# Kernel optimization log

Measured on AMD Instinct MI355X. Metric: run time of the kernel, lower is better.

Reference implementation:

```python
"""Hybrid autoregressive decoder trunk: 4 residual layers, all mixers causal.

Even layers: pre-RMSNorm -> one combined input projection whose columns are split
between token mixer A (chunked causal gMLP spatial gating, 8 channel groups) and
token mixer B (LongNet-style mixture of dilated sliding-window attentions, 8 heads,
QK-norm, NoPE) -> concat -> one output projection -> residual.
Odd layers: pre-RMSNorm -> token mixer C (chunked gated linear attention, GLA) ->
residual.
Every layer: pre-RMSNorm -> gated MLP with causal depthwise conv (width 3) on the
gate branch -> residual.

Input  x: (BATCH, SEQ, D_MODEL) float32 plus per-layer parameters.
Output   : (BATCH, SEQ, D_MODEL).
"""
import jax, jax.numpy as jnp
from jax import lax

D_MODEL = 1024
BATCH = 4
SEQ = 4096
DEPTH = 4

A_GROUPS = 8
A_GROUP_DIM = 64
A_WIDTH = A_GROUPS * A_GROUP_DIM
A_CHUNK = 128
B_HEADS = 8
B_HEAD_DIM = 64
B_WIDTH = B_HEADS * B_HEAD_DIM
B_BRANCHES = ((128, 1), (512, 4), (2048, 16))
B_BLOCK = 128
C_HEADS = 4
C_DK = 128
C_DV = 256
C_GATE_RANK = 16
C_TAU = 16.0
C_CHUNK = 64
D_FF = 2816
CONV_W = 3

EPS = 1e-6
NEG = -1e30
N_EVEN = (DEPTH + 1) // 2
N_ODD = DEPTH // 2
EVEN_IN = 2 * A_WIDTH + 3 * B_WIDTH
ODD_IN = 2 * C_HEADS * C_DK + 2 * C_HEADS * C_DV + C_GATE_RANK


def rms_norm(x, g):
    xf = x.astype(jnp.float32)
    return xf * lax.rsqrt(jnp.mean(xf * xf, -1, keepdims=True) + EPS) * g.astype(jnp.float32)


def layer_norm(x, g, b):
    xf = x.astype(jnp.float32)
    mu = jnp.mean(xf, -1, keepdims=True)
    xc = xf - mu
    return xc * lax.rsqrt(jnp.mean(xc * xc, -1, keepdims=True) + EPS) * g + b


def causal_dwconv(h, w, b):
    S = h.shape[1]
    hp = jnp.pad(h, ((0, 0), (CONV_W - 1, 0), (0, 0)))
    out = b
    for k in range(CONV_W):
        out = out + hp[:, k:k + S] * w[k]
    return out


def chunked_gmlp(u, v, ln_g, ln_b, w_s, b_s):
    Bn, S, _ = u.shape
    nc = S // A_CHUNK
    vn = layer_norm(v, ln_g, ln_b).reshape(Bn, nc, A_CHUNK, A_GROUPS, A_GROUP_DIM)
    causal = jnp.tril(jnp.ones((A_CHUNK, A_CHUNK), dtype=bool))
    ws = jnp.where(causal[None], w_s.astype(jnp.float32), 0.0)
    mixed = jnp.einsum('gts,bnsgc->bntgc', ws, vn) + b_s.astype(jnp.float32).T[:, :, None]
    return u.astype(jnp.float32) * mixed.reshape(Bn, S, A_WIDTH)


def dilated_branch(q, k, v, window, dilation):
    """q, k, v: (B, H, S, hd) float32. Query t attends to t, t-d, ..., t-window.
    Keys are gathered by stride: positions m*d + r form residue subsequences, on
    which the pattern is a causal band of width window//d, evaluated in 128-blocks
    (current + previous block). Returns normalised output and log-denominator."""
    Bn, H, S, hd = q.shape
    span = dilation * B_BLOCK
    Sp = -(-S // span) * span
    M = Sp // dilation
    nb = M // B_BLOCK
    n_back = window // dilation

    def to_blocks(t):
        t = jnp.pad(t, ((0, 0), (0, 0), (0, Sp - S), (0, 0)))
        t = t.reshape(Bn, H, M, dilation, hd)
        t = jnp.moveaxis(t, 3, 2)
        return t.reshape(Bn, H, dilation, nb, B_BLOCK, hd)

    def band(t):
        tp = jnp.pad(t, ((0, 0), (0, 0), (0, 0), (1, 0), (0, 0), (0, 0)))
        return jnp.concatenate([tp[:, :, :, :-1], tp[:, :, :, 1:]], axis=4)

    qb = to_blocks(q)
    kk = band(to_blocks(k))
    vv = band(to_blocks(v))

    i = jnp.arange(B_BLOCK)[:, None]
    j = jnp.arange(2 * B_BLOCK)[None, :]
    dist = B_BLOCK + i - j
    in_band = (dist >= 0) & (dist <= n_back)
    valid = in_band[None] & ((jnp.arange(nb) > 0)[:, None, None] | (j >= B_BLOCK)[None])

    s = jnp.einsum('bhrnic,bhrnjc->bhrnij', qb, kk) * (hd ** -0.5)
    s = jnp.where(valid, s, NEG)
    m = jnp.max(s, -1, keepdims=True)
    p = jnp.exp(s - m)
    den = jnp.sum(p, -1)
    o = jnp.einsum('bhrnij,bhrnjc->bhrnic', p, vv) / den[..., None]
    lse = m[..., 0] + jnp.log(den)

    def from_blocks(t):
        tail = t.shape[5:]
        t = t.reshape((Bn, H, dilation, M) + tail)
        t = jnp.moveaxis(t, 2, 3).reshape((Bn, H, Sp) + tail)
        return t[:, :, :S]

    return from_blocks(o), from_blocks(lse)


def even_mixer(h, w_in, a_ln_g, a_ln_b, a_ws, a_bs, q_g, k_g, w_out):
    Bn, S, _ = h.shape
    z = h @ w_in
    u, v, q, k, vb = jnp.split(
        z, [A_WIDTH, 2 * A_WIDTH, 2 * A_WIDTH + B_WIDTH, 2 * A_WIDTH + 2 * B_WIDTH], axis=-1)
    a_out = chunked_gmlp(jax.nn.gelu(u, approximate=False), jax.nn.gelu(v, approximate=False),
                         a_ln_g, a_ln_b, a_ws, a_bs)

    def heads(t):
        return t.reshape(Bn, S, B_HEADS, B_HEAD_DIM).transpose(0, 2, 1, 3)

    qh = rms_norm(heads(q), q_g)
    kh = rms_norm(heads(k), k_g)
    vh = heads(vb).astype(jnp.float32)
    outs, lses = [], []
    for window, dilation in B_BRANCHES:
        o_r, l_r = dilated_branch(qh, kh, vh, window, dilation)
        outs.append(o_r)
        lses.append(l_r)
    wts = jax.nn.softmax(jnp.stack(lses), axis=0)
    o = jnp.einsum('rbhs,rbhsc->bhsc', wts, jnp.stack(outs))
    b_out = o.transpose(0, 2, 1, 3).reshape(Bn, S, B_WIDTH)
    return jnp.concatenate([a_out, b_out], axis=-1).astype(h.dtype) @ w_out


def gla_chunked(q, k, v, log_a):
    Bn, H, S, dk = q.shape
    dv = v.shape[-1]
    nc = S // C_CHUNK

    def rs(t):
        return t.reshape(Bn, H, nc, C_CHUNK, t.shape[-1])

    q, k, v, log_a = rs(q), rs(k), rs(v), rs(log_a)
    b = jnp.cumsum(log_a, axis=3)
    b_last = b[:, :, :, -1:]
    q_t = q * jnp.exp(b)
    k_t = k * jnp.exp(-b)
    k_s = k * jnp.exp(b_last - b)
    causal = jnp.tril(jnp.ones((C_CHUNK, C_CHUNK), dtype=bool))
    attn = jnp.where(causal, jnp.einsum('bhnik,bhnjk->bhnij', q_t, k_t), 0.0)
    o_intra = jnp.einsum('bhnij,bhnjv->bhniv', attn, v)
    kv = jnp.einsum('bhnjk,bhnjv->bhnkv', k_s, v)
    decay = jnp.exp(b_last[:, :, :, 0])

    def step(state, inp):
        kv_n, d_n = inp
        return d_n[..., None] * state + kv_n, state

    init = jnp.zeros((Bn, H, dk, dv), jnp.float32)
    _, states = lax.scan(step, init, (jnp.moveaxis(kv, 2, 0), jnp.moveaxis(decay, 2, 0)))
    states = jnp.moveaxis(states, 0, 2)
    o_inter = jnp.einsum('bhnik,bhnkv->bhniv', q_t, states)
    return (o_intra + o_inter).reshape(Bn, H, S, dv)


def gla_mixer(h, w_in, w_a2, b_a, head_g, w_out):
    Bn, S, _ = h.shape
    hk, hv = C_HEADS * C_DK, C_HEADS * C_DV
    z = h @ w_in
    q, k, v, r, ga = jnp.split(z, [hk, 2 * hk, 2 * hk + hv, 2 * hk + 2 * hv], axis=-1)

    def heads(t, dh):
        return t.reshape(Bn, S, C_HEADS, dh).transpose(0, 2, 1, 3).astype(jnp.float32)

    log_a = jax.nn.log_sigmoid((ga @ w_a2 + b_a).astype(jnp.float32)) / C_TAU
    o = gla_chunked(heads(q, C_DK) * (C_DK ** -0.5), heads(k, C_DK), heads(v, C_DV),
                    heads(log_a, C_DK))
    o = rms_norm(o, head_g)
    o = o.transpose(0, 2, 1, 3).reshape(Bn, S, hv) * jax.nn.silu(r.astype(jnp.float32))
    return o.astype(h.dtype) @ w_out


def conv_ffn(h, w_gate, w_up, conv_w, conv_b, w_down):
    g = causal_dwconv(h @ w_gate, conv_w, conv_b)
    return (jax.nn.silu(g) * (h @ w_up)) @ w_down


def setup_inputs(seed: int = 0) -> dict:
    key = jax.random.key(seed)
    ks = iter(jax.random.split(key, 32))

    def nrm(shape, scale):
        return jax.random.normal(next(ks), shape, jnp.float32) * scale

    res = (2 * DEPTH) ** -0.5
    return {
        "x": nrm((BATCH, SEQ, D_MODEL), 1.0),
        "norm_mix_g": 1.0 + nrm((DEPTH, D_MODEL), 0.1),
        "norm_ffn_g": 1.0 + nrm((DEPTH, D_MODEL), 0.1),
        "ev_w_in": nrm((N_EVEN, D_MODEL, EVEN_IN), D_MODEL ** -0.5),
        "ev_a_ln_g": 1.0 + nrm((N_EVEN, A_WIDTH), 0.1),
        "ev_a_ln_b": nrm((N_EVEN, A_WIDTH), 0.02),
        "ev_a_ws": nrm((N_EVEN, A_GROUPS, A_CHUNK, A_CHUNK), A_CHUNK ** -0.5),
        "ev_a_bs": 1.0 + nrm((N_EVEN, A_GROUPS, A_CHUNK), 0.1),
        "ev_q_g": 1.0 + nrm((N_EVEN, B_HEAD_DIM), 0.1),
        "ev_k_g": 1.0 + nrm((N_EVEN, B_HEAD_DIM), 0.1),
        "ev_w_out": nrm((N_EVEN, A_WIDTH + B_WIDTH, D_MODEL), (A_WIDTH + B_WIDTH) ** -0.5 * res),
        "od_w_in": nrm((N_ODD, D_MODEL, ODD_IN), D_MODEL ** -0.5),
        "od_w_a2": nrm((N_ODD, C_GATE_RANK, C_HEADS * C_DK), C_GATE_RANK ** -0.5),
        "od_b_a": nrm((N_ODD, C_HEADS * C_DK), 0.5),
        "od_head_g": 1.0 + nrm((N_ODD, C_DV), 0.1),
        "od_w_out": nrm((N_ODD, C_HEADS * C_DV, D_MODEL), (C_HEADS * C_DV) ** -0.5 * res),
        "ffn_w_gate": nrm((DEPTH, D_MODEL, D_FF), D_MODEL ** -0.5),
        "ffn_w_up": nrm((DEPTH, D_MODEL, D_FF), D_MODEL ** -0.5),
        "ffn_conv_w": nrm((DEPTH, CONV_W, D_FF), CONV_W ** -0.5),
        "ffn_conv_b": nrm((DEPTH, D_FF), 0.02),
        "ffn_w_down": nrm((DEPTH, D_FF, D_MODEL), D_FF ** -0.5 * res),
    }


def reference(x, norm_mix_g, norm_ffn_g,
              ev_w_in, ev_a_ln_g, ev_a_ln_b, ev_a_ws, ev_a_bs, ev_q_g, ev_k_g, ev_w_out,
              od_w_in, od_w_a2, od_b_a, od_head_g, od_w_out,
              ffn_w_gate, ffn_w_up, ffn_conv_w, ffn_conv_b, ffn_w_down):
    for layer in range(DEPTH):
        h = rms_norm(x, norm_mix_g[layer]).astype(x.dtype)
        if layer % 2 == 0:
            e = layer // 2
            mix = even_mixer(h, ev_w_in[e], ev_a_ln_g[e], ev_a_ln_b[e], ev_a_ws[e], ev_a_bs[e],
                             ev_q_g[e], ev_k_g[e], ev_w_out[e])
        else:
            o = layer // 2
            mix = gla_mixer(h, od_w_in[o], od_w_a2[o], od_b_a[o], od_head_g[o], od_w_out[o])
        x = x + mix.astype(x.dtype)
        h = rms_norm(x, norm_ffn_g[layer]).astype(x.dtype)
        x = x + conv_ffn(h, ffn_w_gate[layer], ffn_w_up[layer], ffn_conv_w[layer],
                         ffn_conv_b[layer], ffn_w_down[layer]).astype(x.dtype)
    return x
```

## Files before the change

### kernel.hip

```cpp
#include <hip/hip_runtime.h>
#include <cstdio>
#include <cstdint>

#define LAS __attribute__((address_space(3)))
#define GAS __attribute__((address_space(1)))
typedef unsigned short bf16_t;
typedef short bf16x8 __attribute__((ext_vector_type(8)));
typedef float f32x4 __attribute__((ext_vector_type(4)));
typedef float f32x2 __attribute__((ext_vector_type(2)));
typedef unsigned u32x4 __attribute__((ext_vector_type(4)));
typedef unsigned u32x2 __attribute__((ext_vector_type(2)));

constexpr int D = 1024, BATCH = 4, SEQ = 4096, M = BATCH * SEQ, DEPTH = 4;
constexpr int EV_N = 2560, OD_N = 3072, OD_NSRC = 3088, FF = 2816, GU_N = 2 * FF;
constexpr float EPS = 1e-6f;

constexpr size_t MiB = 1u << 20;
constexpr size_t WS_CTL = 0, CTL_ZERO_BYTES = 1 * MiB;
constexpr size_t WS_RSQ = 1 * MiB;
constexpr size_t WS_LNP = 2 * MiB;
constexpr size_t WS_GA = 3 * MiB;
constexpr size_t WS_HALO = 4 * MiB;
constexpr size_t WS_FIXP = 6 * MiB;
constexpr size_t WS_FIXU = 8 * MiB;
constexpr size_t WS_SMALLW = 10 * MiB;
constexpr size_t WS_WMIX = 12 * MiB;
constexpr size_t OFF_EVIN = 0, OFF_EVOUT = 10 * MiB, OFF_ODIN = 14 * MiB, OFF_ODOUT = 26 * MiB;
constexpr size_t WS_WFFN = 42 * MiB;
constexpr size_t OFF_WDOWN = 11 * MiB;
constexpr size_t WS_XB = 60 * MiB;
constexpr size_t WS_Z = 92 * MiB;
constexpr size_t WS_AUX = 188 * MiB;
constexpr size_t WS_END = 252 * MiB;
constexpr int CW_BAR = 4096;

constexpr int NWAVES = 8;
constexpr int RSTD_OFF_ = 131072 + 5120, PAR_OFF_ = 131072 + 13312;
__device__ __forceinline__ unsigned f2bf(float f) { unsigned u = __builtin_bit_cast(unsigned, f); return (u + 0x7fffu + ((u >> 16) & 1u)) >> 16; }
__device__ __forceinline__ unsigned pk2(float lo, float hi) { return f2bf(lo) | (f2bf(hi) << 16); }
__device__ __forceinline__ float bf2f(unsigned short h) { return __builtin_bit_cast(float, (unsigned)h << 16); }
typedef __bf16 bf2_t __attribute__((ext_vector_type(2)));
__device__ __forceinline__ unsigned cvt_pk_bf16(float lo, float hi) { const bf2_t r = __builtin_convertvector((f32x2){lo, hi}, bf2_t); return __builtin_bit_cast(unsigned, r); }
__device__ __forceinline__ float silu_f(float x) { return x * __builtin_amdgcn_rcpf(1.0f + __expf(-x)); }
__device__ __forceinline__ f32x2 gelu_pk(f32x2 v) {
    const f32x2 av = __builtin_elementwise_abs(v), d = av * 0.2316418882f + 1.0f;
    f32x2 t; t.x = __builtin_amdgcn_rcpf(d.x); t.y = __builtin_amdgcn_rcpf(d.y);
    f32x2 q = t * 0.5307027145f + (-0.7265760135f); q = q * t + 0.7107068705f; q = q * t + (-0.142248368f); q = q * t + 0.127414796f; q = q * t;
    const f32x2 s = (v * v) * (-0.72134752044f);
    f32x2 e; e.x = __builtin_amdgcn_exp2f(s.x); e.y = __builtin_amdgcn_exp2f(s.y);
    const f32x2 m = v * (q * e), r = v - m;
    f32x2 o; o.x = v.x < 0.f ? m.x : r.x; o.y = v.y < 0.f ? m.y : r.y; return o;
}
__device__ __forceinline__ f32x4 gelu4(f32x4 v) { f32x2 a = gelu_pk((f32x2){v[0], v[1]}), b = gelu_pk((f32x2){v[2], v[3]}); return (f32x4){a.x, a.y, b.x, b.y}; }
__device__ __forceinline__ float sum4(f32x4 v) { return (v[0] + v[1]) + (v[2] + v[3]); }
__device__ __forceinline__ float dot4(f32x4 v) { return (v[0] * v[0] + v[1] * v[1]) + (v[2] * v[2] + v[3] * v[3]); }
__device__ __forceinline__ u32x4 pack8(f32x4 a, f32x4 b) { u32x4 w; w.x = cvt_pk_bf16(a[0], a[1]); w.y = cvt_pk_bf16(a[2], a[3]); w.z = cvt_pk_bf16(b[0], b[1]); w.w = cvt_pk_bf16(b[2], b[3]); return w; }

namespace pg8 {
constexpr int BM = 256, BK = 64, HALF = 128, HTB = HALF * BK * 2, STAGE_BYTES = 8 * HTB, NXCD = 8, WGM = 8;
__host__ __device__ __forceinline__ int lds_byte(int r, int c) { const int st = (r >> 4) * 2 + (c >> 5), rr = r & 15, cc = c & 31, ob = rr * 64 + cc * 2; return st * 1024 + (ob ^ (((ob >> 9) & 1) << 5)); }
__host__ __device__ __forceinline__ void stage_rc(int b, int& R, int& C) { const int st = b / 1024, sb = b % 1024, swz = sb ^ (((sb >> 9) & 1) << 5); R = (st >> 1) * 16 + swz / 64; C = (st & 1) * 32 + (swz % 64) / 2; }
__host__ __device__ __forceinline__ int perm32(int rho) { const int n = rho >> 4, i = rho & 15; return 8 * (i >> 2) + 4 * n + (i & 3); }
struct Unit { int pm, pn, ui; };
struct Gemm { const bf16_t* A; const bf16_t* Bt; int M, N, K, lda; };
struct StaticOrder {
    int nM, nN, nwg, G, c;
    __device__ void init(int M_, int N_, int G_, int c_) { nM = M_ / BM; nN = N_ / BM; nwg = nM * nN; G = G_; c = c_; }
    __device__ bool next(int i, Unit& u) const {
        const long L = (long)i * G + c; if (L >= nwg) return false;
        int wgid = (int)L; { const int q = nwg / NXCD, r = nwg % NXCD, xcd = wgid % NXCD, off = wgid / NXCD; wgid = (xcd < r ? xcd * (q + 1) : r * (q + 1) + (xcd - r) * q) + off; }
        const int nig = WGM * nN, gid = wgid / nig, fm = gid * WGM, gsz = (nM - fm) < WGM ? (nM - fm) : WGM;
        u.pm = fm + ((wgid % nig) % gsz); u.pn = (wgid % nig) / gsz; u.ui = i; return true;
    }
};
template <class Epi>
__device__ __forceinline__ void gemm_phase(LAS unsigned char* lds, const Gemm g, const StaticOrder& S, const Epi& E, const int tid) {
    const int wid = __builtin_amdgcn_readfirstlane(tid >> 6), lane = tid & 63, wr = wid >> 2, wc = wid & 3, fr = lane & 15, fq = lane >> 4;
    const int K = g.K, nt = K / BK, lda = g.lda;
    unsigned voffA[2], voffB[2];
#pragma unroll
    for (int i = 0; i < 2; ++i) { int R, C; stage_rc(tid * 16 + i * 8192, R, C); const int Rb = (R & ~31) + perm32(R & 31);
        voffA[i] = (unsigned)(R * lda + C) * 2u; voffB[i] = (unsigned)(Rb * K + C) * 2u; }
    const size_t kstep = (size_t)(BK * 2);
    const size_t hstepA = (size_t)HALF * lda * 2, hstepB = (size_t)HALF * K * 2;
    const size_t tstepA = 2 * hstepA, tstepB = 2 * hstepB;
    const unsigned ldsw = (unsigned)wid * 1024u;
    const int aoff = lds_byte(wr * 64 + fr, fq * 8), boff = lds_byte(wc * 32 + fr, fq * 8);
#define PG8_SA(b, h) (((b) * 2 + (h)) * HTB)
#define PG8_SB(b, h) ((4 + (b) * 2 + (h)) * HTB)
#define PG8_STAGE(bufoff, gbase, voff) do { _Pragma("unroll") for (int _i = 0; _i < 2; ++_i) \
        __builtin_amdgcn_global_load_lds((const unsigned*)((const char*)(gbase) + (voff)[_i]), (LAS unsigned*)(lds + (bufoff) + ldsw + _i * 8192), 16, 0, 0); } while (0)
#define PG8_LDA(dst, b, h) do { _Pragma("unroll") for (int m = 0; m < 4; ++m) _Pragma("unroll") for (int k = 0; k < 2; ++k) dst[m][k] = *(const LAS bf16x8*)(lds + PG8_SA(b, h) + aoff + m * 2048 + k * 1024); } while (0)
#define PG8_LDB(dst, b, h) do { _Pragma("unroll") for (int n = 0; n < 2; ++n) _Pragma("unroll") for (int k = 0; k < 2; ++k) dst[n][k] = *(const LAS bf16x8*)(lds + PG8_SB(b, h) + boff + n * 2048 + k * 1024); } while (0)
#define PG8_MMA(ai, bj, At, Bt) do { __builtin_amdgcn_s_setprio(1); _Pragma("unroll") for (int m = 0; m < 4; ++m) _Pragma("unroll") for (int n = 0; n < 2; ++n) _Pragma("unroll") for (int k = 0; k < 2; ++k) \
        acc[ai][bj][m][n] = __builtin_amdgcn_mfma_f32_16x16x32_bf16(Bt[n][k], At[m][k], acc[ai][bj][m][n], 0, 0, 0); __builtin_amdgcn_s_setprio(0); } while (0)
#define PG8_WAIT_V(n) asm volatile("s_waitcnt vmcnt(" #n ")" ::: "memory")
#define PG8_WAIT_L(n) asm volatile("s_waitcnt lgkmcnt(" #n ")" ::: "memory")
#define PG8_BAR __builtin_amdgcn_s_barrier()
#define PG8_SCHED __builtin_amdgcn_sched_barrier(0)
    Unit cur, nxt; int ui = 0;
    if (!S.next(0, cur)) return;
    f32x4 acc[2][2][4][2];
#pragma unroll
    for (int a = 0; a < 2; ++a)
#pragma unroll
        for (int b = 0; b < 2; ++b)
#pragma unroll
            for (int m = 0; m < 4; ++m)
#pragma unroll
                for (int n = 0; n < 2; ++n) acc[a][b][m][n] = (f32x4){0.f, 0.f, 0.f, 0.f};
    bf16x8 At[4][2], B0[2][2], B1[2][2];
    const char* cA = (const char*)g.A + (size_t)cur.pm * tstepA; const char* cB = (const char*)g.Bt + (size_t)cur.pn * tstepB;
    PG8_STAGE(PG8_SB(0, 0), cB, voffB); PG8_STAGE(PG8_SB(0, 1), cB + hstepB, voffB); PG8_STAGE(PG8_SA(0, 0), cA, voffA); PG8_STAGE(PG8_SA(0, 1), cA + hstepA, voffA);
    if (wr == 1) PG8_BAR;
    PG8_WAIT_V(2); PG8_BAR;
    PG8_STAGE(PG8_SB(1, 0), cB + kstep, voffB); PG8_STAGE(PG8_SA(1, 0), cA + kstep, voffA); PG8_STAGE(PG8_SB(1, 1), cB + hstepB + kstep, voffB);
    PG8_WAIT_V(6); PG8_BAR;
    for (;;) {
        const bool has_next = S.next(ui + 1, nxt);
        const char* nA = has_next ? (const char*)g.A + (size_t)nxt.pm * tstepA : cA; const char* nB = has_next ? (const char*)g.Bt + (size_t)nxt.pn * tstepB : cB;
        for (int t = 0; t < nt; t += 2) {
            const bool last = (t == nt - 2);
            const char* a1 = cA + (size_t)(t + 1) * kstep;
            const char* a2 = last ? nA : cA + (size_t)(t + 2) * kstep; const char* b2 = last ? nB : cB + (size_t)(t + 2) * kstep;
            const char* a3 = a2 + kstep; const char* b3 = b2 + kstep;
            PG8_LDB(B0, 0, 0); PG8_LDB(B1, 0, 1); PG8_SCHED; PG8_LDA(At, 0, 0); PG8_STAGE(PG8_SA(1, 1), a1 + hstepA, voffA);
            PG8_WAIT_V(8); PG8_WAIT_L(0); PG8_BAR; PG8_MMA(0, 0, At, B0); PG8_MMA(0, 1, At, B1); PG8_BAR; PG8_SCHED;
            PG8_LDA(At, 0, 1); PG8_STAGE(PG8_SB(0, 0), b2, voffB); PG8_STAGE(PG8_SB(0, 1), b2 + hstepB, voffB); PG8_STAGE(PG8_SA(0, 0), a2, voffA);
            PG8_WAIT_V(8); PG8_WAIT_L(0); PG8_BAR; PG8_MMA(1, 0, At, B0); PG8_MMA(1, 1, At, B1); PG8_BAR; PG8_SCHED;
            PG8_LDB(B0, 1, 0); PG8_LDB(B1, 1, 1); PG8_SCHED; PG8_LDA(At, 1, 0); PG8_STAGE(PG8_SA(0, 1), a2 + hstepA, voffA);
            PG8_WAIT_V(8); PG8_WAIT_L(0); PG8_BAR; PG8_MMA(0, 0, At, B0); PG8_MMA(0, 1, At, B1); PG8_BAR; PG8_SCHED;
            PG8_LDA(At, 1, 1); PG8_STAGE(PG8_SB(1, 0), b3, voffB); PG8_STAGE(PG8_SB(1, 1), b3 + hstepB, voffB); PG8_STAGE(PG8_SA(1, 0), a3, voffA);
            PG8_WAIT_V(8); PG8_WAIT_L(0); PG8_BAR; PG8_MMA(1, 0, At, B0); PG8_MMA(1, 1, At, B1); PG8_BAR; PG8_SCHED;
        }
        if (wr == 0) PG8_BAR;
        E(acc, cur, wr, wc, fr, fq);
        if (!has_next) break;
#pragma unroll
        for (int a = 0; a < 2; ++a)
#pragma unroll
            for (int b = 0; b < 2; ++b)
#pragma unroll
                for (int m = 0; m < 4; ++m)
#pragma unroll
                    for (int n = 0; n < 2; ++n) acc[a][b][m][n] = (f32x4){0.f, 0.f, 0.f, 0.f};
        cur = nxt; cA = nA; cB = nB; ++ui;
        if (wr == 1) PG8_BAR;
    }
    PG8_WAIT_V(0);
    PG8_BAR;
#undef PG8_SA
#undef PG8_SB
#undef PG8_STAGE
#undef PG8_LDA
#undef PG8_LDB
#undef PG8_MMA
#undef PG8_WAIT_V
#undef PG8_WAIT_L
#undef PG8_BAR
#undef PG8_SCHED
}
}
using pg8::Unit;

__device__ __forceinline__ void row_rstd(const LAS float* rstd, int lrow, float (&rs)[2][4]) {
#pragma unroll
    for (int ai = 0; ai < 2; ++ai)
#pragma unroll
        for (int m = 0; m < 4; ++m) rs[ai][m] = rstd[lrow + ai * 128 + m * 16];
}
__device__ __forceinline__ void stage_rstd(LAS unsigned char* lds, const GAS float* rsq, const int tid, const int extra) {
    LAS float* out = (LAS float*)(lds + RSTD_OFF_);
    const size_t r0 = (size_t)2048 * (blockIdx.x & 7);
    f32x4 p[4][4];
#pragma unroll
    for (int j = 0; j < 4; ++j)
#pragma unroll
        for (int q = 0; q < 4; ++q) p[j][q] = *(const GAS f32x4*)(rsq + (r0 + tid + 512 * j) * 16 + 4 * q);
#pragma unroll
    for (int j = 0; j < 4; ++j) out[tid + 512 * j] = rsqrtf(((sum4(p[j][0]) + sum4(p[j][1])) + (sum4(p[j][2]) + sum4(p[j][3]))) * (1.0f / 1024.0f) + EPS);
    (void)extra;
}

struct EpiEvenIn {
    GAS bf16_t* Z; const LAS float* rstd; GAS float* lnp; const LAS float* qkg;
    __device__ __forceinline__ void operator()(const f32x4 (&acc)[2][2][4][2], const Unit& u, int wr, int wc, int fr, int fq) const {
        asm volatile("" : "+v"(fr), "+v"(fq));
        const int rowb = u.pm * 256 + wr * 64 + fr, kind = u.pn >> 1;
        float rs[2][4]; row_rstd(rstd, (u.pm & 7) * 256 + wr * 64 + fr, rs);
        if (kind == 1 || kind == 3) {
            const LAS float* g = qkg + ((kind == 1) ? 0 : 64);
            f32x4 gv[2][2];
#pragma unroll
            for (int bj = 0; bj < 2; ++bj)
#pragma unroll
                for (int n = 0; n < 2; ++n) gv[bj][n] = *(const LAS f32x4*)(g + 32 * bj + 8 * fq + 4 * n);
#pragma unroll
            for (int ai = 0; ai < 2; ++ai)
#pragma unroll
                for (int m = 0; m < 4; ++m) {
                    float ss = 0.f;
#pragma unroll
                    for (int bj = 0; bj < 2; ++bj)
#pragma unroll
                        for (int n = 0; n < 2; ++n) ss += dot4(acc[ai][bj][m][n]);
                    ss += __shfl_xor(ss, 16); ss += __shfl_xor(ss, 32);
                    const float r = rs[ai][m], rh = rsqrtf(ss * r * r * (1.0f / 64.0f) + EPS) * r;
                    GAS bf16_t* rowp = Z + (size_t)(rowb + ai * 128 + m * 16) * EV_N + u.pn * 256 + 64 * wc + 8 * fq;
#pragma unroll
                    for (int bj = 0; bj < 2; ++bj) *(GAS u32x4*)(rowp + 32 * bj) = pack8(acc[ai][bj][m][0] * rh * gv[bj][0], acc[ai][bj][m][1] * rh * gv[bj][1]);
                }
        } else {
#pragma unroll
            for (int ai = 0; ai < 2; ++ai)
#pragma unroll
                for (int m = 0; m < 4; ++m) {
                    const float r = rs[ai][m]; const int row = rowb + ai * 128 + m * 16;
                    GAS bf16_t* rowp = Z + (size_t)row * EV_N + u.pn * 256 + 32 * wc + 8 * fq;
                    float s1 = 0.f, s2 = 0.f;
#pragma unroll
                    for (int bj = 0; bj < 2; ++bj) {
                        f32x4 v0 = acc[ai][bj][m][0] * r, v1 = acc[ai][bj][m][1] * r;
                        if (kind != 4) { v0 = gelu4(v0); v1 = gelu4(v1); }
                        if (kind == 2) { s1 += sum4(v0) + sum4(v1); s2 += dot4(v0) + dot4(v1); }
                        *(GAS u32x4*)(rowp + 128 * bj) = pack8(v0, v1);
                    }
                    if (kind == 2) {
                        s1 += __shfl_xor(s1, 16); s1 += __shfl_xor(s1, 32); s2 += __shfl_xor(s2, 16); s2 += __shfl_xor(s2, 32);
                        if (fq == 0) *(GAS f32x2*)(lnp + ((size_t)row * 8 + (u.pn & 1) * 4 + wc) * 2) = (f32x2){s1, s2};
                    }
                }
        }
    }
};

struct EpiOddIn {
    GAS bf16_t* Z; const LAS float* rstd;
    __device__ __forceinline__ void operator()(const f32x4 (&acc)[2][2][4][2], const Unit& u, int wr, int wc, int fr, int fq) const {
        asm volatile("" : "+v"(fr), "+v"(fq));
        const int rowb = u.pm * 256 + wr * 64 + fr;
        float rs[2][4]; row_rstd(rstd, (u.pm & 7) * 256 + wr * 64 + fr, rs);
        const float sc = (u.pn < 2) ? 0.08838834764831845f : 1.0f; const bool act = (u.pn >= 8);
#pragma unroll
        for (int ai = 0; ai < 2; ++ai)
#pragma unroll
            for (int m = 0; m < 4; ++m) {
                const float r = rs[ai][m] * sc;
                GAS bf16_t* rowp = Z + (size_t)(rowb + ai * 128 + m * 16) * OD_N + u.pn * 256 + 32 * wc + 8 * fq;
#pragma unroll
                for (int bj = 0; bj < 2; ++bj) {
                    f32x4 v0 = acc[ai][bj][m][0] * r, v1 = acc[ai][bj][m][1] * r;
                    if (act) {
#pragma unroll
                        for (int e = 0; e < 4; ++e) { v0[e] = silu_f(v0[e]); v1[e] = silu_f(v1[e]); }
                    }
                    *(GAS u32x4*)(rowp + 128 * bj) = pack8(v0, v1);
                }
            }
    }
};

struct EpiRes {
    const GAS float* xin; GAS float* xout; GAS bf16_t* xb; GAS float* rsq;
    __device__ __forceinline__ void operator()(const f32x4 (&acc)[2][2][4][2], const Unit& u, int wr, int wc, int fr, int fq) const {
        asm volatile("" : "+v"(fr), "+v"(fq));
        const int rowb = u.pm * 256 + wr * 64 + fr;
#pragma unroll
        for (int ai = 0; ai < 2; ++ai)
#pragma unroll
            for (int m = 0; m < 4; ++m) {
                const int row = rowb + ai * 128 + m * 16; const size_t off = (size_t)row * D + u.pn * 256 + 32 * wc + 8 * fq;
                float ss = 0.f;
#pragma unroll
                for (int bj = 0; bj < 2; ++bj) {
                    const f32x4 o0 = *(const GAS f32x4*)(xin + off + 128 * bj) + acc[ai][bj][m][0], o1 = *(const GAS f32x4*)(xin + off + 128 * bj + 4) + acc[ai][bj][m][1];
                    *(GAS f32x4*)(xout + off + 128 * bj) = o0; *(GAS f32x4*)(xout + off + 128 * bj + 4) = o1;
                    *(GAS u32x4*)(xb + off + 128 * bj) = pack8(o0, o1);
                    ss += dot4(o0) + dot4(o1);
                }
                ss += __shfl_xor(ss, 16); ss += __shfl_xor(ss, 32);
                if (fq == 0) rsq[(size_t)row * 16 + u.pn * 4 + wc] = ss;
            }
    }
};

#define DPP_MOV(old, src, ctrl, bc) __builtin_bit_cast(float, __builtin_amdgcn_update_dpp(__builtin_bit_cast(int, (float)(old)), __builtin_bit_cast(int, (float)(src)), (ctrl), 0xf, 0xf, (bc)))

struct EpiF1 {
    GAS bf16_t* H; const LAS float* rstd; const LAS float* par; GAS float* halo; GAS float* fixp; GAS float* fixu; LAS float* ldsx;
    __device__ __forceinline__ void operator()(const f32x4 (&acc)[2][2][4][2], const Unit& u, int wr, int wc, int fr, int fq) const {
        asm volatile("" : "+v"(fr), "+v"(fq));
        const int rowb = u.pm * 256 + wr * 64 + fr, ch0 = u.pn * 128 + 32 * wc + 8 * fq, lc = 32 * wc + 8 * fq;
        float rs[2][4]; row_rstd(rstd, (u.pm & 7) * 256 + wr * 64 + fr, rs);
        f32x4 w0[2], w1[2], w2[2], bb[2];
        const LAS float* pp = par + u.ui * 512 + lc;
#pragma unroll
        for (int n = 0; n < 2; ++n) { w0[n] = *(const LAS f32x4*)(pp + 4 * n); w1[n] = *(const LAS f32x4*)(pp + 128 + 4 * n); w2[n] = *(const LAS f32x4*)(pp + 256 + 4 * n); bb[n] = *(const LAS f32x4*)(pp + 384 + 4 * n); }
        if (fr >= 14) {
#pragma unroll
            for (int ai = 0; ai < 2; ++ai)
#pragma unroll
                for (int n = 0; n < 2; ++n) {
                    const f32x4 gvl = acc[ai][0][3][n] * rs[ai][3];
                    *(LAS f32x4*)(ldsx + ((ai * 2 + wr) * 2 + (fr - 14)) * 128 + lc + 4 * n) = gvl;
                    if (ai == 1 && wr == 1) *(GAS f32x4*)(halo + ((size_t)u.pm * 2 + (fr - 14)) * FF + ch0 + 4 * n) = gvl;
                }
        }
        asm volatile("s_waitcnt lgkmcnt(0)" ::: "memory"); __builtin_amdgcn_s_barrier(); asm volatile("" ::: "memory");
        const bool fix = (u.pm & 15) != 0;
#pragma unroll
        for (int ai = 0; ai < 2; ++ai) {
            const int blk = ai * 2 + wr;
            f32x4 pv[2];
#pragma unroll
            for (int n = 0; n < 2; ++n) {
                pv[n] = (f32x4){0.f, 0.f, 0.f, 0.f};
                if (blk > 0 && fr >= 14) pv[n] = *(const LAS f32x4*)(ldsx + ((blk - 1) * 2 + (fr - 14)) * 128 + lc + 4 * n);
            }
#pragma unroll
            for (int m = 0; m < 4; ++m) {
                const float r = rs[ai][m]; const int row = rowb + ai * 128 + m * 16;
                f32x4 hv[2], pre[2], upv[2], cur[2];
#pragma unroll
                for (int n = 0; n < 2; ++n) {
                    cur[n] = acc[ai][0][m][n] * r; upv[n] = acc[ai][1][m][n] * r;
#pragma unroll
                    for (int e = 0; e < 4; ++e) {
                        const float c = cur[n][e], p = pv[n][e];
                        const float t1 = DPP_MOV(0.f, p, 0x10F, true);
                        const float g1 = DPP_MOV(t1, c, 0x111, false);
                        const float t2 = DPP_MOV(0.f, p, 0x10E, true);
                        const float g2 = DPP_MOV(t2, c, 0x112, false);
                        const float pr = bb[n][e] + w2[n][e] * c + w1[n][e] * g1 + w0[n][e] * g2;
                        pre[n][e] = pr; hv[n][e] = silu_f(pr) * upv[n][e];
                    }
                }
                *(GAS u32x4*)(H + (size_t)row * FF + ch0) = pack8(hv[0], hv[1]);
                if (fix && blk == 0 && m == 0 && fr < 2) {
#pragma unroll
                    for (int n = 0; n < 2; ++n) { *(GAS f32x4*)(fixp + ((size_t)u.pm * 2 + fr) * FF + ch0 + 4 * n) = pre[n]; *(GAS f32x4*)(fixu + ((size_t)u.pm * 2 + fr) * FF + ch0 + 4 * n) = upv[n]; }
                }
                pv[0] = cur[0]; pv[1] = cur[1];
            }
        }
    }
};

#define XB_TMO      128
#define XB_XCNT(j)  (256  + 64 * (j))
#define XB_XSUB(j)  (1280 + 64 * (j))
#define XB_XGEN(j)  (2304 + 64 * (j))
#define XB_TOP      3328
#define XB_TOPGEN   3392
#define XCD_BAR_WORDS 3456
#define XB_SPIN_CAP (1u << 18)
__device__ __forceinline__ unsigned xb_ld(unsigned* p)              { return __hip_atomic_load(p, __ATOMIC_RELAXED, __HIP_MEMORY_SCOPE_AGENT); }
__device__ __forceinline__ unsigned xb_add(unsigned* p, unsigned v) { return __hip_atomic_fetch_add(p, v, __ATOMIC_RELAXED, __HIP_MEMORY_SCOPE_AGENT); }
__device__ __forceinline__ unsigned xb_xcc_id() { return (unsigned)__builtin_amdgcn_s_getreg((3 << 11) | 20) & 0xFu; }
#define XB_SPIN(cond, bar) do { unsigned _sp = 0; while (cond) { __builtin_amdgcn_s_sleep(1); \
    if ((++_sp & 255u) == 0u) { if (xb_ld(&(bar)[XB_TMO])) break; if (_sp > XB_SPIN_CAP) { atomicAdd(&(bar)[XB_TMO], 1u); break; } } } } while (0)
struct XcdBarrier { unsigned* bar; unsigned x; volatile LAS unsigned* st; };
__device__ __forceinline__ XcdBarrier xcd_barrier_post(unsigned* bar, volatile LAS unsigned* st) {
    XcdBarrier b; b.bar = bar; b.x = xb_xcc_id(); b.st = st;
    if (threadIdx.x == 0) (void)xb_add(&bar[XB_XCNT(b.x)], 1u);
    return b;
}
__device__ __forceinline__ void xcd_barrier_complete(unsigned* bar, unsigned x, unsigned& nloc, unsigned& nx) {
    const unsigned G = gridDim.x * gridDim.y * gridDim.z;
    unsigned sum, cnt, mine, sp = 0u;
    for (;;) {
        sum = 0u; cnt = 0u; mine = 0u;
#pragma unroll
        for (unsigned j = 0; j < 16; ++j) { const unsigned c = xb_ld(&bar[XB_XCNT(j)]); sum += c; cnt += (c > 0u) ? 1u : 0u; mine = (j == x) ? c : mine; }
        if (sum == G) break;
        __builtin_amdgcn_s_sleep(1);
        if ((++sp & 255u) == 0u) { if (xb_ld(&bar[XB_TMO])) break; if (sp > XB_SPIN_CAP) { atomicAdd(&bar[XB_TMO], 1u); break; } }
    }
    nloc = mine > 0u ? mine : 1u; nx = cnt > 0u ? cnt : 1u;
}
__device__ __forceinline__ void xcd_barrier(const XcdBarrier& b) {
    asm volatile("s_waitcnt vmcnt(0)" ::: "memory");
    __syncthreads();
    if (threadIdx.x == 0) {
        unsigned* bar = b.bar;
        __builtin_amdgcn_s_waitcnt(0);
        unsigned nloc = b.st[0], nx = b.st[1];
        if (nloc == 0u) { xcd_barrier_complete(bar, b.x, nloc, nx); b.st[0] = nloc; b.st[1] = nx; }
        const unsigned old = xb_add(&bar[XB_XSUB(b.x)], 1u);
        const unsigned gen = old / nloc;
        if (old + 1u == (gen + 1u) * nloc) {
            __builtin_amdgcn_fence(__ATOMIC_RELEASE, "agent");
            asm volatile("s_waitcnt vmcnt(0)" ::: "memory");
            const unsigned og = xb_add(&bar[XB_TOP], 1u);
            const unsigned tg = og / nx;
            if (og + 1u == (tg + 1u) * nx) xb_add(&bar[XB_TOPGEN], 1u);
            else XB_SPIN(xb_ld(&bar[XB_TOPGEN]) == tg, bar);
            __builtin_amdgcn_fence(__ATOMIC_ACQUIRE, "agent");
            xb_add(&bar[XB_XGEN(b.x)], 1u);
            asm volatile("s_waitcnt vmcnt(0)" ::: "memory");
        } else {
            XB_SPIN(xb_ld(&bar[XB_XGEN(b.x)]) == gen, bar);
            __builtin_amdgcn_fence(__ATOMIC_ACQUIRE, "agent");
            asm volatile("s_waitcnt vmcnt(0)" ::: "memory");
        }
    }
    __syncthreads();
}

__device__ __forceinline__ int conv_srccol(const int map, const int nd, bool& second) {
    const int nb = nd >> 5, r = nd & 31; second = false;
    if (map == 1) {
        const int pn = nb >> 3, j = nb & 7, bj = j >> 2, wc = j & 3, kind = pn >> 1, zc = 256 * pn + 64 * wc + 32 * bj;
        if (kind == 1) return 1024 + (zc - 512) + r;
        if (kind == 2) return 512 + (nd - 1024);
        if (kind == 3) return zc + r;
        return nd;
    } else if (map == 2) {
        const int pn = nb >> 3, j = nb & 7; second = (j >> 2) != 0;
        return 128 * pn + 32 * (j & 3) + r;
    }
    return nd;
}
constexpr int CV_STR = 65;
__device__ __forceinline__ void conv_block_item(LAS unsigned char* lds, const GAS float* W, const GAS float* W2, const int ldw, const int K, const int Ndst, const GAS float* gk, GAS bf16_t* WT, const int map, const int item, const int tid) {
    const int nblk = Ndst >> 7, kb = item / nblk, nb = item % nblk, k0 = kb << 7, n0 = nb << 7;
    const int l32 = tid & 31, rg = tid >> 5;
    bool second; const int sc = conv_srccol(map, n0 + 4 * l32, second);
    const GAS float* src = (second ? W2 : W) + (size_t)(k0 + 8 * rg) * ldw + sc;
    f32x4 v[8];
#pragma unroll
    for (int i = 0; i < 8; ++i) v[i] = *(const GAS f32x4*)(src + (size_t)i * ldw);
    if (gk) {
        const f32x4 g0 = *(const GAS f32x4*)(gk + k0 + 8 * rg), g1 = *(const GAS f32x4*)(gk + k0 + 8 * rg + 4);
#pragma unroll
        for (int i = 0; i < 4; ++i) { v[i] = v[i] * g0[i]; v[4 + i] = v[4 + i] * g1[i]; }
    }
    LAS unsigned* T = (LAS unsigned*)lds;
#pragma unroll
    for (int i = 0; i < 4; ++i)
#pragma unroll
        for (int e = 0; e < 4; ++e) T[(4 * l32 + e) * CV_STR + 4 * rg + i] = cvt_pk_bf16(v[2 * i][e], v[2 * i + 1][e]);
    __syncthreads();
    const int c = tid & 15;
#pragma unroll
    for (int p = 0; p < 4; ++p) {
        const int n = (tid >> 4) + 32 * p; const LAS unsigned* r = T + n * CV_STR + 4 * c;
        u32x4 o; o.x = r[0]; o.y = r[1]; o.z = r[2]; o.w = r[3];
        *(GAS u32x4*)(WT + (size_t)(n0 + n) * K + k0 + 8 * c) = o;
    }
    __syncthreads();
}

__device__ __forceinline__ void ph_gmlp_simple(LAS unsigned char* lds, bf16_t* Z, const float* LNP, const float* ln_g, const float* ln_b, const float* wsp, const float* bsp, int tid, int G) {
    LAS float* vn = (LAS float*)lds;
    for (int item = blockIdx.x; item < (M / 128) * 8; item += G) {
        const int chunk = item >> 3, g = item & 7, m0 = chunk * 128;
        for (int idx = tid; idx < 128 * 64; idx += NWAVES * 64) {
            const int s = idx >> 6, c = idx & 63; const size_t row = m0 + s;
            float s1 = 0.f, s2 = 0.f;
            for (int k = 0; k < 8; ++k) { s1 += LNP[(row * 8 + k) * 2]; s2 += LNP[(row * 8 + k) * 2 + 1]; }
            const float mean = s1 * (1.f / 512.f), var = s2 * (1.f / 512.f) - mean * mean, rstd = rsqrtf(var + EPS);
            const float gv = bf2f(Z[row * EV_N + 1024 + 64 * g + c]);
            vn[idx] = (gv - mean) * rstd * ln_g[64 * g + c] + ln_b[64 * g + c];
        }
        __syncthreads();
        for (int idx = tid; idx < 128 * 64; idx += NWAVES * 64) {
            const int t = idx >> 6, c = idx & 63; const size_t row = m0 + t;
            float a = bsp[g * 128 + t];
            const float* wr = wsp + ((size_t)g * 128 + t) * 128;
            for (int s2 = 0; s2 <= t; ++s2) a += wr[s2] * vn[s2 * 64 + c];
            const float gu = bf2f(Z[row * EV_N + 64 * g + c]);
            Z[row * EV_N + 64 * g + c] = (bf16_t)f2bf(gu * a);
        }
        __syncthreads();
    }
}
__device__ __forceinline__ void ph_attn_simple(bf16_t* Z, int gw, int NGW, int lane) {
    for (int wv = gw; wv < M * 8; wv += NGW) {
        const int m = wv >> 3, h = wv & 7, t = m & (SEQ - 1), mb = m - t;
        const float q = bf2f(Z[(size_t)m * EV_N + 512 + 64 * h + lane]);
        float ms[3], ls[3], os[3];
#pragma unroll
        for (int r = 0; r < 3; ++r) {
            const int dil = (r == 0) ? 1 : (r == 1) ? 4 : 16;
            float mx = -1e30f, l = 0.f, o = 0.f;
            for (int j = 0; j <= 128; ++j) {
                const int tk = t - j * dil; if (tk < 0) break;
                const size_t kr = (size_t)(mb + tk) * EV_N;
                float sc = q * bf2f(Z[kr + 1536 + 64 * h + lane]);
#pragma unroll
                for (int o2 = 1; o2 < 64; o2 <<= 1) sc += __shfl_xor(sc, o2);
                const float mn = fmaxf(mx, sc), al = __expf(mx - mn), p = __expf(sc - mn);
                l = l * al + p; o = o * al + p * bf2f(Z[kr + 2048 + 64 * h + lane]); mx = mn;
            }
            ms[r] = mx; ls[r] = l; os[r] = o / l;
        }
        const float l0 = ms[0] + __logf(ls[0]), l1 = ms[1] + __logf(ls[1]), l2 = ms[2] + __logf(ls[2]);
        const float mm = fmaxf(l0, fmaxf(l1, l2)), e0 = __expf(l0 - mm), e1 = __expf(l1 - mm), e2 = __expf(l2 - mm), inv = 1.f / (e0 + e1 + e2);
        Z[(size_t)m * EV_N + 512 + 64 * h + lane] = (bf16_t)f2bf((e0 * os[0] + e1 * os[1] + e2 * os[2]) * inv);
    }
}
__device__ __forceinline__ void ph_ga_simple(const float* X, const float* RSQ, const float* gmix, const float* w_in, float* GA, int gw, int NGW, int lane) {
    for (int m = gw; m < M; m += NGW) {
        float acc[16];
#pragma unroll
        for (int j = 0; j < 16; ++j) acc[j] = 0.f;
        for (int i = 0; i < 16; ++i) {
            const int k = i * 64 + lane; const float xv = X[(size_t)m * D + k] * gmix[k];
            const f32x4* wr = (const f32x4*)(w_in + (size_t)k * OD_NSRC + 3072);
#pragma unroll
            for (int j4 = 0; j4 < 4; ++j4) { const f32x4 w = wr[j4]; acc[4 * j4] += xv * w[0]; acc[4 * j4 + 1] += xv * w[1]; acc[4 * j4 + 2] += xv * w[2]; acc[4 * j4 + 3] += xv * w[3]; }
        }
        float s = 0.f;
        for (int j = 0; j < 16; ++j) s += RSQ[(size_t)m * 16 + j];
        const float rstd = rsqrtf(s * (1.f / 1024.f) + EPS);
#pragma unroll
        for (int j = 0; j < 16; ++j) {
            float v = acc[j];
#pragma unroll
            for (int o = 1; o < 64; o <<= 1) v += __shfl_xor(v, o);
            if (lane == j) GA[(size_t)m * 16 + j] = v * rstd;
        }
    }
}
__device__ __forceinline__ void ph_gla_simple(LAS unsigned char* lds, const bf16_t* Z, const float* GA, const float* w_a2, const float* b_a, float* ORAW, int tid, int G) {
    LAS float* sa = (LAS float*)lds; LAS float* sk = sa + 256; LAS float* sq = sk + 256;
    for (int item = blockIdx.x; item < 16; item += G) {
        const int b = item >> 2, h = item & 3, v = tid;
        float S[128];
#pragma unroll
        for (int k = 0; k < 128; ++k) S[k] = 0.f;
        float wa[16]; float ba = 0.f;
#pragma unroll
        for (int j = 0; j < 16; ++j) wa[j] = 0.f;
        if (v < 128) {
#pragma unroll
            for (int j = 0; j < 16; ++j) wa[j] = w_a2[j * 512 + h * 128 + v];
            ba = b_a[h * 128 + v]; }
        for (int t = 0; t < SEQ; ++t) {
            const size_t m = (size_t)b * SEQ + t; const int buf = (t & 1) * 128;
            if (v < 128) {
                float xg = ba;
#pragma unroll
                for (int j = 0; j < 16; ++j) xg += GA[m * 16 + j] * wa[j];
                const float ls = fminf(xg, 0.f) - log1pf(__expf(-fabsf(xg)));
                sa[buf + v] = __expf(ls * (1.f / 16.f));
                sk[buf + v] = bf2f(Z[m * OD_N + 512 + 128 * h + v]);
                sq[buf + v] = bf2f(Z[m * OD_N + 128 * h + v]);
            }
            __syncthreads();
            if (v < 256) {
                const float vv = bf2f(Z[m * OD_N + 1024 + 256 * h + v]);
                float o = 0.f;
#pragma unroll
                for (int k = 0; k < 128; ++k) { S[k] = sa[buf + k] * S[k] + sk[buf + k] * vv; o += sq[buf + k] * S[k]; }
                ORAW[m * 1024 + 256 * h + v] = o;
            }
        }
        __syncthreads();
    }
}
__device__ __forceinline__ void ph_gla_post_simple(bf16_t* Z, const float* ORAW, const float* head_g, int gw, int NGW, int lane) {
    for (int wv = gw; wv < M * 4; wv += NGW) {
        const int m = wv >> 2, h = wv & 3;
        const f32x4 o = *(const f32x4*)(ORAW + (size_t)m * 1024 + 256 * h + 4 * lane);
        float ss = dot4(o);
#pragma unroll
        for (int k = 1; k < 64; k <<= 1) ss += __shfl_xor(ss, k);
        const float rstd = rsqrtf(ss * (1.f / 256.f) + EPS);
        const f32x4 hg = *(const f32x4*)(head_g + 4 * lane);
        bf16_t* sr = Z + (size_t)m * OD_N + 2048 + 256 * h + 4 * lane;
        bf16_t* dst = Z + (size_t)m * OD_N + 1024 + 256 * h + 4 * lane;
        u32x2 w; w.x = pk2(o[0] * rstd * hg[0] * bf2f(sr[0]), o[1] * rstd * hg[1] * bf2f(sr[1])); w.y = pk2(o[2] * rstd * hg[2] * bf2f(sr[2]), o[3] * rstd * hg[3] * bf2f(sr[3]));
        *(u32x2*)dst = w;
    }
}


typedef short s16x4 __attribute__((ext_vector_type(4)));
__device__ __forceinline__ bf16x8 tr_pair(const LAS unsigned char* p0, const LAS unsigned char* p1) {
    const s16x4 lo = __builtin_amdgcn_ds_read_tr16_b64_v4i16((LAS s16x4*)p0), hi = __builtin_amdgcn_ds_read_tr16_b64_v4i16((LAS s16x4*)p1);
    return __builtin_shufflevector(lo, hi, 0, 1, 2, 3, 4, 5, 6, 7);
}
constexpr int AT_KSTR = 144, AT_VSTR = 160, AT_VOFF = 256 * AT_KSTR;
struct AttnPre { u32x4 k[4], v[4]; bf16x8 q0, q1; };
__device__ __forceinline__ void attn_load(const GAS bf16_t* Z, const int dlog, const int idx, const int tid, AttnPre& P) {
    const int lane = tid & 63, w = tid >> 6, fr = lane & 15, g = lane >> 4;
    const int nbl = 5 - dlog, bh = idx >> 5, b = bh >> 3, h = bh & 7, rn = idx & 31, r = rn >> nbl, n = rn & ((1 << nbl) - 1);
    const size_t mb = (size_t)b * SEQ;
#pragma unroll
    for (int pass = 0; pass < 4; ++pass) {
        const int row = pass * 64 + (tid >> 3), ch = tid & 7, tok = (((128 * (n - 1) + row)) << dlog) + r;
        P.k[pass] = (u32x4){0u, 0u, 0u, 0u}; P.v[pass] = (u32x4){0u, 0u, 0u, 0u};
        if (tok >= 0) { const GAS bf16_t* src = Z + (mb + tok) * EV_N + 64 * h + 8 * ch; P.k[pass] = *(const GAS u32x4*)(src + 1536); P.v[pass] = *(const GAS u32x4*)(src + 2048); }
    }
    const int tq = ((128 * n + 16 * w + fr) << dlog) + r;
    const GAS bf16_t* qp = Z + (mb + tq) * EV_N + 512 + 64 * h;
    P.q0 = *(const GAS bf16x8*)(qp + 8 * g); P.q1 = *(const GAS bf16x8*)(qp + 32 + 8 * g);
}
template <bool FINAL>
__device__ __forceinline__ void attn_run(LAS unsigned char* lds, GAS bf16_t* Z, const int dlog, const int idx0, const int count, const int stride, GAS bf16_t* Pout, GAS float* Lout,
                                         const GAS bf16_t* P1, const GAS bf16_t* P2, const GAS float* L1, const GAS float* L2, const int tid) {
    constexpr bool final = FINAL;
    const int lane = tid & 63, w = __builtin_amdgcn_readfirstlane(tid >> 6), fr = lane & 15, g = lane >> 4;
    AttnPre P;
    if (count > 0) attn_load(Z, dlog, idx0, tid, P);
    for (int it_ = 0; it_ < count; ++it_) {
    const int idx = idx0 + it_ * stride;
    const int nbl = 5 - dlog, bh = idx >> 5, b = bh >> 3, h = bh & 7, rn = idx & 31, r = rn >> nbl, n = rn & ((1 << nbl) - 1);
    const size_t mb = (size_t)b * SEQ;
#pragma unroll
    for (int pass = 0; pass < 4; ++pass) {
        const int row = pass * 64 + (tid >> 3), ch = tid & 7;
        *(LAS u32x4*)(lds + row * AT_KSTR + 16 * ch) = P.k[pass];
        *(LAS u32x4*)(lds + AT_VOFF + row * AT_VSTR + 16 * ch) = P.v[pass];
    }
    const bf16x8 q0 = P.q0, q1 = P.q1;
    const int tq = ((128 * n + 16 * w + fr) << dlog) + r;
    __syncthreads();
    if (it_ + 1 < count) attn_load(Z, dlog, idx + stride, tid, P);
    f32x4 st[9];
#pragma unroll
    for (int kt = 0; kt < 9; ++kt) {
        const LAS unsigned char* kr = lds + (16 * w + 16 * kt + fr) * AT_KSTR + 16 * g;
        const bf16x8 a0 = *(const LAS bf16x8*)kr, a1 = *(const LAS bf16x8*)(kr + 64);
        f32x4 c = (f32x4){0.f, 0.f, 0.f, 0.f};
        c = __builtin_amdgcn_mfma_f32_16x16x32_bf16(a0, q0, c, 0, 0, 0);
        c = __builtin_amdgcn_mfma_f32_16x16x32_bf16(a1, q1, c, 0, 0, 0);
        st[kt] = c;
    }
    float mx = -1e30f;
#pragma unroll
    for (int kt = 0; kt < 9; ++kt) {
        const bool tv = (n > 0) || (kt >= 8 - w);
#pragma unroll
        for (int e = 0; e < 4; ++e) {
            const int jj = 4 * g + e;
            bool ok = tv; if (kt == 0) ok = ok && (jj >= fr); if (kt == 8) ok = ok && (jj <= fr);
            const float sv = ok ? st[kt][e] : -1e30f; st[kt][e] = sv; mx = fmaxf(mx, sv);
        }
    }
    mx = fmaxf(mx, __shfl_xor(mx, 16)); mx = fmaxf(mx, __shfl_xor(mx, 32));
    float l = 0.f;
#pragma unroll
    for (int kt = 0; kt < 9; ++kt)
#pragma unroll
        for (int e = 0; e < 4; ++e) { const float p = __expf(st[kt][e] - mx); st[kt][e] = p; l += p; }
    l += __shfl_xor(l, 16); l += __shfl_xor(l, 32);
    f32x4 ot[4];
#pragma unroll
    for (int dt = 0; dt < 4; ++dt) ot[dt] = (f32x4){0.f, 0.f, 0.f, 0.f};
    const int qq = fr >> 2, pp = fr & 3;
#pragma unroll
    for (int ks2 = 0; ks2 < 5; ++ks2) {
        const int T0 = 2 * ks2, T1 = (ks2 < 4) ? 2 * ks2 + 1 : 2 * ks2;
        u32x4 pb; pb.x = cvt_pk_bf16(st[T0][0], st[T0][1]); pb.y = cvt_pk_bf16(st[T0][2], st[T0][3]);
        if (ks2 < 4) { pb.z = cvt_pk_bf16(st[T1][0], st[T1][1]); pb.w = cvt_pk_bf16(st[T1][2], st[T1][3]); } else { pb.z = 0u; pb.w = 0u; }
        const bf16x8 bfrag = __builtin_bit_cast(bf16x8, pb);
        const LAS unsigned char* v0 = lds + AT_VOFF + (16 * w + 16 * T0 + 4 * g + qq) * AT_VSTR + 8 * pp;
        const LAS unsigned char* v1 = lds + AT_VOFF + (16 * w + 16 * T1 + 4 * g + qq) * AT_VSTR + 8 * pp;
#pragma unroll
        for (int dt = 0; dt < 4; ++dt) ot[dt] = __builtin_amdgcn_mfma_f32_16x16x32_bf16(tr_pair(v0 + 32 * dt, v1 + 32 * dt), bfrag, ot[dt], 0, 0, 0);
    }
    const float inv = 1.0f / l, lse = mx + __logf(l);
    if (!final) {
        GAS bf16_t* op = Pout + (mb + tq) * 512 + 64 * h + 4 * g;
#pragma unroll
        for (int dt = 0; dt < 4; ++dt) { u32x2 o; o.x = cvt_pk_bf16(ot[dt][0] * inv, ot[dt][1] * inv); o.y = cvt_pk_bf16(ot[dt][2] * inv, ot[dt][3] * inv); *(GAS u32x2*)(op + 16 * dt) = o; }
        if (g == 0) Lout[(mb + tq) * 8 + h] = lse;
    } else {
        const float l1 = L1[(mb + tq) * 8 + h], l2 = L2[(mb + tq) * 8 + h];
        const float mm = fmaxf(lse, fmaxf(l1, l2)), e0 = __expf(lse - mm), e1 = __expf(l1 - mm), e2 = __expf(l2 - mm), rs = 1.0f / (e0 + e1 + e2);
        const float w0 = e0 * rs * inv, w1 = e1 * rs, w2 = e2 * rs;
        const GAS bf16_t* p1 = P1 + (mb + tq) * 512 + 64 * h + 4 * g; const GAS bf16_t* p2 = P2 + (mb + tq) * 512 + 64 * h + 4 * g;
        GAS bf16_t* op = Z + (mb + tq) * EV_N + 512 + 64 * h + 4 * g;
#pragma unroll
        for (int dt = 0; dt < 4; ++dt) {
            const u32x2 a = *(const GAS u32x2*)(p1 + 16 * dt), c = *(const GAS u32x2*)(p2 + 16 * dt);
            const float r0 = w0 * ot[dt][0] + w1 * bf2f((unsigned short)(a.x & 0xffffu)) + w2 * bf2f((unsigned short)(c.x & 0xffffu));
            const float r1 = w0 * ot[dt][1] + w1 * bf2f((unsigned short)(a.x >> 16)) + w2 * bf2f((unsigned short)(c.x >> 16));
            const float r2 = w0 * ot[dt][2] + w1 * bf2f((unsigned short)(a.y & 0xffffu)) + w2 * bf2f((unsigned short)(c.y & 0xffffu));
            const float r3 = w0 * ot[dt][3] + w1 * bf2f((unsigned short)(a.y >> 16)) + w2 * bf2f((unsigned short)(c.y >> 16));
            u32x2 o; o.x = cvt_pk_bf16(r0, r1); o.y = cvt_pk_bf16(r2, r3); *(GAS u32x2*)(op + 16 * dt) = o;
        }
    }
    __syncthreads();
    }
}
constexpr int GM_STR = 160;
__device__ __forceinline__ void gmlp_item(LAS unsigned char* lds, GAS bf16_t* Z, const GAS float* LNP, const GAS float* ln_g, const GAS float* ln_b, const GAS bf16_t* Wbf, const GAS float* bs, const int item, const int tid) {
    const int lane = tid & 63, w = __builtin_amdgcn_readfirstlane(tid >> 6), fr = lane & 15, g4 = lane >> 4;
    const int chunk = item >> 3, g = item & 7, m0 = chunk * 128;
    {
        const int s = tid >> 2, c0 = (tid & 3) * 16; const size_t row = m0 + s;
        float s1 = 0.f, s2 = 0.f;
#pragma unroll
        for (int k = 0; k < 4; ++k) { const f32x4 p = *(const GAS f32x4*)(LNP + row * 16 + 4 * k); s1 += p[0] + p[2]; s2 += p[1] + p[3]; }
        const float mean = s1 * (1.f / 512.f), var = s2 * (1.f / 512.f) - mean * mean, rstd = rsqrtf(var + EPS);
        const GAS bf16_t* gp = Z + row * EV_N + 1024 + 64 * g + c0;
#pragma unroll
        for (int hh = 0; hh < 2; ++hh) {
            const u32x4 raw = *(const GAS u32x4*)(gp + 8 * hh);
            const f32x4 la = *(const GAS f32x4*)(ln_g + 64 * g + c0 + 8 * hh), lb = *(const GAS f32x4*)(ln_g + 64 * g + c0 + 8 * hh + 4);
            const f32x4 ba = *(const GAS f32x4*)(ln_b + 64 * g + c0 + 8 * hh), bb = *(const GAS f32x4*)(ln_b + 64 * g + c0 + 8 * hh + 4);
            f32x4 x0, x1;
            x0[0] = bf2f((unsigned short)(raw.x & 0xffffu)); x0[1] = bf2f((unsigned short)(raw.x >> 16)); x0[2] = bf2f((unsigned short)(raw.y & 0xffffu)); x0[3] = bf2f((unsigned short)(raw.y >> 16));
            x1[0] = bf2f((unsigned short)(raw.z & 0xffffu)); x1[1] = bf2f((unsigned short)(raw.z >> 16)); x1[2] = bf2f((unsigned short)(raw.w & 0xffffu)); x1[3] = bf2f((unsigned short)(raw.w >> 16));
            x0 = (x0 - mean) * rstd * la + ba; x1 = (x1 - mean) * rstd * lb + bb;
            *(LAS u32x4*)(lds + s * GM_STR + (c0 + 8 * hh) * 2) = pack8(x0, x1);
        }
    }
    __syncthreads();
    f32x4 acc[4];
#pragma unroll
    for (int ct = 0; ct < 4; ++ct) acc[ct] = (f32x4){0.f, 0.f, 0.f, 0.f};
    const int t = 16 * w + fr, qq = fr >> 2, pp = fr & 3;
    const GAS bf16_t* wrow = Wbf + ((size_t)g * 128 + t) * 128 + 8 * g4;
#pragma unroll
    for (int ks = 0; ks < 4; ++ks) {
        if (32 * ks <= 16 * w + 15) {
            const bf16x8 bfr = *(const GAS bf16x8*)(wrow + 32 * ks);
            const LAS unsigned char* a0 = lds + (32 * ks + 8 * g4 + qq) * GM_STR + 8 * pp;
#pragma unroll
            for (int ct = 0; ct < 4; ++ct) acc[ct] = __builtin_amdgcn_mfma_f32_16x16x32_bf16(tr_pair(a0 + 32 * ct, a0 + 4 * GM_STR + 32 * ct), bfr, acc[ct], 0, 0, 0);
        }
    }
    const float bias = bs[g * 128 + t];
    GAS bf16_t* up = Z + (size_t)(m0 + t) * EV_N + 64 * g + 4 * g4;
#pragma unroll
    for (int ct = 0; ct < 4; ++ct) {
        const u32x2 a = *(const GAS u32x2*)(up + 16 * ct);
        u32x2 o; o.x = cvt_pk_bf16(bf2f((unsigned short)(a.x & 0xffffu)) * (acc[ct][0] + bias), bf2f((unsigned short)(a.x >> 16)) * (acc[ct][1] + bias));
        o.y = cvt_pk_bf16(bf2f((unsigned short)(a.y & 0xffffu)) * (acc[ct][2] + bias), bf2f((unsigned short)(a.y >> 16)) * (acc[ct][3] + bias));
        *(GAS u32x2*)(up + 16 * ct) = o;
    }
    __syncthreads();
}


constexpr int GL_GAL = 0, GL_SEG = 4096, GL_A = 8192;
constexpr int G1_KSSTR = 144, G1_V = GL_A + 128 * G1_KSSTR, GL_VSTR = 544;
constexpr int G3_QSTR = 272, G3_KT = GL_A + 64 * G3_QSTR, G3_V = G3_KT + 64 * G3_QSTR, G3_SSQ = G3_V + 64 * GL_VSTR;
__device__ __forceinline__ void gla_decay(LAS unsigned char* lds, const GAS float* GA, const GAS float* w_a2, const GAS float* b_a, const int h, const size_t m0, const int tid, float (&bl)[2][8], float (&tot)[2]) {
    LAS float* gal = (LAS float*)(lds + GL_GAL); LAS float* seg = (LAS float*)(lds + GL_SEG);
    const int kp = tid & 63, s8 = tid >> 6;
    if (tid < 256) *(LAS f32x4*)(gal + 4 * tid) = *(const GAS f32x4*)(GA + m0 * 16 + 4 * tid);
    float wa[2][16], ba[2];
#pragma unroll
    for (int c = 0; c < 2; ++c) {
#pragma unroll
        for (int j = 0; j < 16; ++j) wa[c][j] = w_a2[j * 512 + 128 * h + 2 * kp + c];
        ba[c] = b_a[128 * h + 2 * kp + c]; }
    __syncthreads();
    float run[2] = {0.f, 0.f};
#pragma unroll
    for (int i = 0; i < 8; ++i) {
        const LAS f32x4* gr = (const LAS f32x4*)(gal + (8 * s8 + i) * 16);
        const f32x4 g0 = gr[0], g1 = gr[1], g2 = gr[2], g3 = gr[3];
#pragma unroll
        for (int c = 0; c < 2; ++c) {
            float x = ba[c];
#pragma unroll
            for (int j = 0; j < 4; ++j) x += g0[j] * wa[c][j] + g1[j] * wa[c][4 + j] + g2[j] * wa[c][8 + j] + g3[j] * wa[c][12 + j];
            const float ls = fminf(x, 0.f) - __logf(1.0f + __expf(-fabsf(x)));
            run[c] += ls * (1.0f / 16.0f); bl[c][i] = run[c];
        }
    }
    *(LAS f32x2*)(seg + s8 * 128 + 2 * kp) = (f32x2){run[0], run[1]};
    __syncthreads();
    float pre[2] = {0.f, 0.f}; tot[0] = 0.f; tot[1] = 0.f;
#pragma unroll
    for (int q = 0; q < 8; ++q) { const f32x2 sv = *(const LAS f32x2*)(seg + q * 128 + 2 * kp); if (q < s8) { pre[0] += sv.x; pre[1] += sv.y; } tot[0] += sv.x; tot[1] += sv.y; }
#pragma unroll
    for (int i = 0; i < 8; ++i) { bl[0][i] += pre[0]; bl[1][i] += pre[1]; }
}
__device__ __forceinline__ void gla_stage_v(LAS unsigned char* vl, const GAS bf16_t* Z, const int h, const size_t m0, const int tid) {
#pragma unroll
    for (int p = 0; p < 4; ++p) { const int idx = p * 512 + tid, t = idx >> 5, ch = idx & 31;
        *(LAS u32x4*)(vl + t * GL_VSTR + 16 * ch) = *(const GAS u32x4*)(Z + (m0 + t) * OD_N + 1024 + 256 * h + 8 * ch); }
}
__device__ __forceinline__ void gla_g1_item(LAS unsigned char* lds, const GAS bf16_t* Z, const GAS float* GA, const GAS float* w_a2, const GAS float* b_a, GAS bf16_t* KVT, GAS float* DEC, const int item, const int tid) {
    const int lane = tid & 63, w = __builtin_amdgcn_readfirstlane(tid >> 6), fr = lane & 15, g = lane >> 4;
    const int bh = item >> 6, n = item & 63, h = bh & 3; const size_t m0 = (size_t)(bh >> 2) * SEQ + 64 * n;
    float bl[2][8], tot[2];
    gla_decay(lds, GA, w_a2, b_a, h, m0, tid, bl, tot);
    const int kp = tid & 63, s8 = tid >> 6;
    {
        float ks[2][8];
#pragma unroll
        for (int i = 0; i < 8; ++i) {
            const unsigned kk = *(const GAS unsigned*)(Z + (m0 + 8 * s8 + i) * OD_N + 512 + 128 * h + 2 * kp);
            ks[0][i] = bf2f((unsigned short)(kk & 0xffffu)) * __expf(tot[0] - bl[0][i]); ks[1][i] = bf2f((unsigned short)(kk >> 16)) * __expf(tot[1] - bl[1][i]);
        }
#pragma unroll
        for (int c = 0; c < 2; ++c)
            *(LAS u32x4*)(lds + GL_A + (2 * kp + c) * G1_KSSTR + 16 * s8) = pack8((f32x4){ks[c][0], ks[c][1], ks[c][2], ks[c][3]}, (f32x4){ks[c][4], ks[c][5], ks[c][6], ks[c][7]});
        if (s8 == 0) *(GAS f32x2*)(DEC + (size_t)item * 128 + 2 * kp) = (f32x2){__expf(tot[0]), __expf(tot[1])};
    }
    gla_stage_v(lds + G1_V, Z, h, m0, tid);
    __syncthreads();
    const LAS unsigned char* ar = lds + GL_A + (16 * w + fr) * G1_KSSTR + 16 * g;
    const bf16x8 a0 = *(const LAS bf16x8*)ar, a1 = *(const LAS bf16x8*)(ar + 64);
    const int qq = fr >> 2, pp = fr & 3;
    const LAS unsigned char* vb = lds + G1_V + (8 * g + qq) * GL_VSTR + 8 * pp;
    GAS bf16_t* outp = KVT + (size_t)item * 32768 + (size_t)fr * 128 + 16 * w + 4 * g;
#pragma unroll
    for (int vt = 0; vt < 16; ++vt) {
        f32x4 c = (f32x4){0.f, 0.f, 0.f, 0.f};
        c = __builtin_amdgcn_mfma_f32_16x16x32_bf16(a0, tr_pair(vb + 32 * vt, vb + 4 * GL_VSTR + 32 * vt), c, 0, 0, 0);
        c = __builtin_amdgcn_mfma_f32_16x16x32_bf16(a1, tr_pair(vb + 32 * GL_VSTR + 32 * vt, vb + 36 * GL_VSTR + 32 * vt), c, 0, 0, 0);
        u32x2 o; o.x = cvt_pk_bf16(c[0], c[1]); o.y = cvt_pk_bf16(c[2], c[3]);
        *(GAS u32x2*)(outp + (size_t)vt * 16 * 128) = o;
    }
    __syncthreads();
}
__device__ __forceinline__ void gla_scan(GAS bf16_t* KVT, const GAS float* DEC, const int tid, const int G) {
    for (int gid = blockIdx.x * (NWAVES * 64) + tid; gid < 16 * 8192; gid += G * NWAVES * 64) {
        const int bh = gid >> 13, off = (gid & 8191) * 4, k4 = gid & 31;
        GAS bf16_t* p = KVT + (size_t)bh * 64 * 32768 + off; const GAS float* dp = DEC + (size_t)bh * 64 * 128 + 4 * k4;
        f32x4 S = (f32x4){0.f, 0.f, 0.f, 0.f};
        for (int n0 = 0; n0 < 64; n0 += 8) {
            u32x2 kv[8]; f32x4 dc[8];
#pragma unroll
            for (int i = 0; i < 8; ++i) { kv[i] = *(const GAS u32x2*)(p + (size_t)(n0 + i) * 32768); dc[i] = *(const GAS f32x4*)(dp + (n0 + i) * 128); }
#pragma unroll
            for (int i = 0; i < 8; ++i) {
                u32x2 o; o.x = cvt_pk_bf16(S[0], S[1]); o.y = cvt_pk_bf16(S[2], S[3]);
                *(GAS u32x2*)(p + (size_t)(n0 + i) * 32768) = o;
                S[0] = dc[i][0] * S[0] + bf2f((unsigned short)(kv[i].x & 0xffffu)); S[1] = dc[i][1] * S[1] + bf2f((unsigned short)(kv[i].x >> 16));
                S[2] = dc[i][2] * S[2] + bf2f((unsigned short)(kv[i].y & 0xffffu)); S[3] = dc[i][3] * S[3] + bf2f((unsigned short)(kv[i].y >> 16));
            }
        }
    }
}
__device__ __forceinline__ void gla_g3_item(LAS unsigned char* lds, GAS bf16_t* Z, const GAS float* GA, const GAS float* w_a2, const GAS float* b_a, const GAS bf16_t* KVT, const GAS float* head_g, const int item, const int tid) {
    const int lane = tid & 63, w = __builtin_amdgcn_readfirstlane(tid >> 6), fr = lane & 15, g = lane >> 4;
    const int bh = item >> 6, n = item & 63, h = bh & 3; const size_t m0 = (size_t)(bh >> 2) * SEQ + 64 * n;
    float bl[2][8], tot[2];
    gla_decay(lds, GA, w_a2, b_a, h, m0, tid, bl, tot);
    const int kp = tid & 63, s8 = tid >> 6;
#pragma unroll
    for (int i = 0; i < 8; ++i) {
        const int t = 8 * s8 + i;
        const unsigned qv = *(const GAS unsigned*)(Z + (m0 + t) * OD_N + 128 * h + 2 * kp), kv = *(const GAS unsigned*)(Z + (m0 + t) * OD_N + 512 + 128 * h + 2 * kp);
        const float e0 = __expf(bl[0][i]), e1 = __expf(bl[1][i]), f0 = __expf(-bl[0][i]), f1 = __expf(-bl[1][i]);
        *(LAS unsigned*)(lds + GL_A + t * G3_QSTR + 4 * kp) = cvt_pk_bf16(bf2f((unsigned short)(qv & 0xffffu)) * e0, bf2f((unsigned short)(qv >> 16)) * e1);
        *(LAS unsigned*)(lds + G3_KT + t * G3_QSTR + 4 * kp) = cvt_pk_bf16(bf2f((unsigned short)(kv & 0xffffu)) * f0, bf2f((unsigned short)(kv >> 16)) * f1);
    }
    gla_stage_v(lds + G3_V, Z, h, m0, tid);
    __syncthreads();
    u32x4 pb[4][2];
#pragma unroll
    for (int tt = 0; tt < 4; ++tt) {
        bf16x8 qf[4];
#pragma unroll
        for (int ks = 0; ks < 4; ++ks) qf[ks] = *(const LAS bf16x8*)(lds + GL_A + (16 * tt + fr) * G3_QSTR + 64 * ks + 16 * g);
        u32x2 pk[4];
#pragma unroll
        for (int jt = 0; jt < 4; ++jt) {
            if (jt <= tt) {
                f32x4 c = (f32x4){0.f, 0.f, 0.f, 0.f};
#pragma unroll
                for (int ks = 0; ks < 4; ++ks) c = __builtin_amdgcn_mfma_f32_16x16x32_bf16(*(const LAS bf16x8*)(lds + G3_KT + (16 * jt + fr) * G3_QSTR + 64 * ks + 16 * g), qf[ks], c, 0, 0, 0);
                if (jt == tt) {
#pragma unroll
                    for (int e = 0; e < 4; ++e) c[e] = (4 * g + e <= fr) ? c[e] : 0.f;
                }
                pk[jt].x = cvt_pk_bf16(c[0], c[1]); pk[jt].y = cvt_pk_bf16(c[2], c[3]);
            } else { pk[jt].x = 0u; pk[jt].y = 0u; }
        }
        pb[tt][0] = (u32x4){pk[0].x, pk[0].y, pk[1].x, pk[1].y}; pb[tt][1] = (u32x4){pk[2].x, pk[2].y, pk[3].x, pk[3].y};
    }
    const int qq = fr >> 2, pp = fr & 3;
    f32x4 acc[2][4];
    float ssq[4] = {0.f, 0.f, 0.f, 0.f};
#pragma unroll
    for (int vi = 0; vi < 2; ++vi) {
        const int vt = 2 * w + vi;
        bf16x8 sf[4];
        const GAS bf16_t* sp = KVT + (size_t)item * 32768 + (size_t)(16 * vt + fr) * 128 + 8 * g;
#pragma unroll
        for (int ks = 0; ks < 4; ++ks) sf[ks] = *(const GAS bf16x8*)(sp + 32 * ks);
        const LAS unsigned char* vb = lds + G3_V + (4 * g + qq) * GL_VSTR + 32 * vt + 8 * pp;
        const bf16x8 va = tr_pair(vb, vb + 16 * GL_VSTR), vc = tr_pair(vb + 32 * GL_VSTR, vb + 48 * GL_VSTR);
#pragma unroll
        for (int tt = 0; tt < 4; ++tt) {
            f32x4 c = (f32x4){0.f, 0.f, 0.f, 0.f};
#pragma unroll
            for (int ks = 0; ks < 4; ++ks) c = __builtin_amdgcn_mfma_f32_16x16x32_bf16(sf[ks], *(const LAS bf16x8*)(lds + GL_A + (16 * tt + fr) * G3_QSTR + 64 * ks + 16 * g), c, 0, 0, 0);
            c = __builtin_amdgcn_mfma_f32_16x16x32_bf16(va, __builtin_bit_cast(bf16x8, pb[tt][0]), c, 0, 0, 0);
            if (tt >= 2) c = __builtin_amdgcn_mfma_f32_16x16x32_bf16(vc, __builtin_bit_cast(bf16x8, pb[tt][1]), c, 0, 0, 0);
            acc[vi][tt] = c; ssq[tt] += dot4(c);
        }
    }
    LAS float* sl = (LAS float*)(lds + G3_SSQ);
#pragma unroll
    for (int tt = 0; tt < 4; ++tt) { float v = ssq[tt]; v += __shfl_xor(v, 16); v += __shfl_xor(v, 32); if (g == 0) sl[w * 64 + 16 * tt + fr] = v; }
    __syncthreads();
#pragma unroll
    for (int tt = 0; tt < 4; ++tt) {
        float tsum = 0.f;
#pragma unroll
        for (int q = 0; q < 8; ++q) tsum += sl[q * 64 + 16 * tt + fr];
        const float rstd = rsqrtf(tsum * (1.0f / 256.0f) + EPS);
#pragma unroll
        for (int vi = 0; vi < 2; ++vi) {
            const int vc0 = 32 * w + 16 * vi + 4 * g;
            const f32x4 hg = *(const GAS f32x4*)(head_g + vc0);
            GAS bf16_t* row = Z + (m0 + 16 * tt + fr) * OD_N + 256 * h + vc0;
            const u32x2 sr = *(const GAS u32x2*)(row + 2048);
            const f32x4 c = acc[vi][tt];
            u32x2 o; o.x = cvt_pk_bf16(c[0] * rstd * hg[0] * bf2f((unsigned short)(sr.x & 0xffffu)), c[1] * rstd * hg[1] * bf2f((unsigned short)(sr.x >> 16)));
            o.y = cvt_pk_bf16(c[2] * rstd * hg[2] * bf2f((unsigned short)(sr.y & 0xffffu)), c[3] * rstd * hg[3] * bf2f((unsigned short)(sr.y >> 16)));
            *(GAS u32x2*)(row + 1024) = o;
        }
    }
    __syncthreads();
}
__device__ __forceinline__ void ga_group(LAS unsigned char* lds, const GAS bf16_t* XB, const GAS float* RSQ, const GAS bf16_t* WGA, GAS float* GA, const int grp, const int tid) {
    const int lane = tid & 63, w = __builtin_amdgcn_readfirstlane(tid >> 6), fr = lane & 15, g = lane >> 4, tt = w & 3, kh = w >> 2;
    const GAS bf16_t* ap = XB + (size_t)(64 * grp + 16 * tt + fr) * D + 512 * kh + 8 * g; const GAS bf16_t* bp = WGA + (size_t)fr * D + 512 * kh + 8 * g;
    f32x4 c = (f32x4){0.f, 0.f, 0.f, 0.f};
#pragma unroll 4
    for (int ks = 0; ks < 16; ++ks) c = __builtin_amdgcn_mfma_f32_16x16x32_bf16(*(const GAS bf16x8*)(ap + 32 * ks), *(const GAS bf16x8*)(bp + 32 * ks), c, 0, 0, 0);
    LAS float* pl = (LAS float*)lds;
#pragma unroll
    for (int e = 0; e < 4; ++e) pl[(kh * 64 + 16 * tt + 4 * g + e) * 16 + fr] = c[e];
    __syncthreads();
    for (int i = tid; i < 64 * 16; i += NWAVES * 64) {
        const int t = i >> 4; const size_t row = (size_t)64 * grp + t;
        float s = 0.f;
#pragma unroll
        for (int q = 0; q < 4; ++q) s += sum4(*(const GAS f32x4*)(RSQ + row * 16 + 4 * q));
        GA[row * 16 + (i & 15)] = (pl[i] + pl[1024 + i]) * rsqrtf(s * (1.0f / 1024.0f) + EPS);
    }
    __syncthreads();
}

constexpr int RING_BYTES = 131072, LDSCTL_OFF = RING_BYTES, MISC_OFF = LDSCTL_OFF + 320, LDSX_OFF = RING_BYTES + 1024, RSTD_OFF = RING_BYTES + 5120, PAR_OFF = RING_BYTES + 13312, LDS_BYTES = 163840;
constexpr int NPHASE = 1 + 8 * DEPTH;
struct Args { const float* in[21]; float* out; unsigned char* ws; int ph_lo, ph_hi, li, pad; };

#define GIN(i) ((const GAS float*)inp[i])
__global__ void __launch_bounds__(NWAVES * 64, 2) mega(Args args) {
    extern __shared__ __attribute__((aligned(16))) unsigned char lds_raw[];
    LAS unsigned char* lds = (LAS unsigned char*)lds_raw;
    volatile LAS unsigned* MISC = (volatile LAS unsigned*)(lds + MISC_OFF);
    const int G = gridDim.x;
    unsigned* ctl = (unsigned*)(args.ws + WS_CTL);
    for (int u = threadIdx.x; u < (LDS_BYTES - LDSCTL_OFF) / 4; u += NWAVES * 64) ((LAS unsigned*)(lds + LDSCTL_OFF))[u] = 0u;
    __syncthreads();
    XcdBarrier bar = xcd_barrier_post(ctl + CW_BAR + args.li * XCD_BAR_WORDS, MISC + 8);

    typedef const float* cfp_t;
    const __attribute__((address_space(4))) cfp_t* inp0 = (const __attribute__((address_space(4))) cfp_t*)__builtin_amdgcn_kernarg_segment_ptr();

    bool first = true;
    for (int ph = args.ph_lo; ph < args.ph_hi; ++ph) {
        if (ph > 0) { const int L_ = (ph - 1) >> 3, sub_ = (ph - 1) & 7; if (sub_ == 6 || ((L_ & 1) == 0 && sub_ == 3)) continue; }
        if (!first) xcd_barrier(bar);
        first = false;
        const __attribute__((address_space(4))) cfp_t* inp = inp0; asm volatile("" : "+s"(inp));
        unsigned char* ws = args.ws; asm volatile("" : "+s"(ws));
        int tid = threadIdx.x; asm volatile("" : "+v"(tid));
        const int lane = tid & 63, wave = __builtin_amdgcn_readfirstlane(tid >> 6);
        const int gw = blockIdx.x * NWAVES + wave, NGW = G * NWAVES;
        LAS float* scr = (LAS float*)(lds + wave * 16384);
        GAS float* X = (GAS float*)args.out; asm volatile("" : "+s"(X));
        GAS bf16_t* XB = (GAS bf16_t*)(ws + WS_XB); GAS bf16_t* Z = (GAS bf16_t*)(ws + WS_Z);
        GAS float* RSQ = (GAS float*)(ws + WS_RSQ); GAS float* LNP = (GAS float*)(ws + WS_LNP);
        GAS float* HALO = (GAS float*)(ws + WS_HALO); GAS float* FIXP = (GAS float*)(ws + WS_FIXP); GAS float* FIXU = (GAS float*)(ws + WS_FIXU);
        GAS bf16_t* WGU = (GAS bf16_t*)(ws + WS_WFFN); GAS bf16_t* WDN = (GAS bf16_t*)(ws + WS_WFFN + OFF_WDOWN);
        if (ph == 0) {
            constexpr int I_EVIN = 8 * (EV_N / 128), I_SQ = 8 * 8, I_ODIN = 8 * (OD_N / 128);
            constexpr int PER = I_EVIN + I_SQ + I_ODIN + I_SQ;
            for (int it = blockIdx.x; it < 2 * PER; it += G) {
                const int e = it / PER; int r = it % PER;
                if (r < I_EVIN) { conv_block_item(lds, GIN(3) + (size_t)e * D * EV_N, nullptr, EV_N, D, EV_N, GIN(1) + (size_t)(2 * e) * D, (GAS bf16_t*)(ws + WS_WMIX + OFF_EVIN) + (size_t)e * EV_N * D, 1, r, tid); continue; } r -= I_EVIN;
                if (r < I_SQ) { conv_block_item(lds, GIN(10) + (size_t)e * D * D, nullptr, D, D, D, nullptr, (GAS bf16_t*)(ws + WS_WMIX + OFF_EVOUT) + (size_t)e * D * D, 0, r, tid); continue; } r -= I_SQ;
                if (r < I_ODIN) { conv_block_item(lds, GIN(11) + (size_t)e * D * OD_NSRC, nullptr, OD_NSRC, D, OD_N, GIN(1) + (size_t)(2 * e + 1) * D, (GAS bf16_t*)(ws + WS_WMIX + OFF_ODIN) + (size_t)e * OD_N * D, 0, r, tid); continue; } r -= I_ODIN;
                conv_block_item(lds, GIN(15) + (size_t)e * D * D, nullptr, D, D, D, nullptr, (GAS bf16_t*)(ws + WS_WMIX + OFF_ODOUT) + (size_t)e * D * D, 0, r, tid);
            }
            for (int i = blockIdx.x * (NWAVES * 64) + tid; i < 2 * 8 * 128 * 128; i += G * NWAVES * 64) {
                const int tt = (i >> 7) & 127, ss = i & 127;
                ((GAS bf16_t*)(ws + WS_SMALLW))[i] = (bf16_t)((ss <= tt) ? f2bf(GIN(6)[i]) : 0u);
            }
            for (int i = blockIdx.x * (NWAVES * 64) + tid; i < 2 * 16 * 1024; i += G * NWAVES * 64) {
                const int o = i >> 14, j = (i >> 10) & 15, k = i & 1023;
                ((GAS bf16_t*)(ws + WS_SMALLW + 512 * 1024))[i] = (bf16_t)f2bf(GIN(11)[((size_t)o * D + k) * OD_NSRC + 3072 + j] * GIN(1)[(size_t)(2 * o + 1) * D + k]);
            }
            for (int m = gw; m < M; m += NGW) {
                const f32x4* xr = (const f32x4*)(GIN(0) + (size_t)m * D) + lane; f32x4 v[4]; float s = 0.f;
#pragma unroll
                for (int j = 0; j < 4; ++j) { v[j] = xr[64 * j]; s += dot4(v[j]); }
#pragma unroll
                for (int o = 1; o < 64; o <<= 1) s += __shfl_xor(s, o);
                u32x2* o8 = (u32x2*)(XB + (size_t)m * D) + lane;
#pragma unroll
                for (int j = 0; j < 4; ++j) { u32x2 w; w.x = pk2(v[j][0], v[j][1]); w.y = pk2(v[j][2], v[j][3]); o8[64 * j] = w; }
                if (lane < 16) RSQ[(size_t)m * 16 + lane] = (lane == 0) ? s : 0.f;
            }
        } else {
            const int L = (ph - 1) >> 3, sub = (ph - 1) & 7, e = L >> 1; const bool even = (L & 1) == 0;
            if (sub == 0) {
                pg8::StaticOrder S;
                if (even) {
                    pg8::Gemm g{(const bf16_t*)XB, (const bf16_t*)(ws + WS_WMIX + OFF_EVIN) + (size_t)e * EV_N * D, M, EV_N, D, D}; S.init(M, EV_N, G, (int)blockIdx.x);
                    stage_rstd(lds, RSQ, tid, 0);
                    if (tid < 128) ((LAS float*)(lds + PAR_OFF))[tid] = (tid < 64) ? GIN(8)[e * 64 + tid] * 0.125f : GIN(9)[e * 64 + tid - 64];
                    __syncthreads();
                    EpiEvenIn E{Z, (const LAS float*)(lds + RSTD_OFF), LNP, (const LAS float*)(lds + PAR_OFF)};
                    pg8::gemm_phase<EpiEvenIn>(lds, g, S, E, tid);
                } else {
                    pg8::Gemm g{(const bf16_t*)XB, (const bf16_t*)(ws + WS_WMIX + OFF_ODIN) + (size_t)e * OD_N * D, M, OD_N, D, D}; S.init(M, OD_N, G, (int)blockIdx.x);
                    stage_rstd(lds, RSQ, tid, 0);
                    __syncthreads();
                    EpiOddIn E{Z, (const LAS float*)(lds + RSTD_OFF)};
                    pg8::gemm_phase<EpiOddIn>(lds, g, S, E, tid);
                    for (int grp = blockIdx.x; grp < M / 64; grp += G) ga_group(lds, XB, RSQ, (const GAS bf16_t*)(ws + WS_SMALLW + 512 * 1024) + (size_t)e * 16 * D, (GAS float*)(ws + WS_GA), grp, tid);
                }
            } else if (sub == 1) {
                if (even) {
                    GAS bf16_t* P1 = (GAS bf16_t*)(ws + WS_AUX); GAS bf16_t* P2 = (GAS bf16_t*)(ws + WS_AUX + 16 * MiB); GAS float* L1 = (GAS float*)(ws + WS_AUX + 32 * MiB); GAS float* L2 = L1 + (size_t)M * 8;
                    const int cnt = (1024 - (int)blockIdx.x + G - 1) / G;
                    attn_run<false>(lds, Z, 0, blockIdx.x, cnt, G, P1, L1, nullptr, nullptr, nullptr, nullptr, tid);
                    attn_run<false>(lds, Z, 2, blockIdx.x, cnt, G, P2, L2, nullptr, nullptr, nullptr, nullptr, tid);
                    for (int it = blockIdx.x; it < 1024; it += G) gmlp_item(lds, Z, LNP, GIN(4) + e * 512, GIN(5) + e * 512, (const GAS bf16_t*)(ws + WS_SMALLW) + (size_t)e * 8 * 128 * 128, GIN(7) + e * 8 * 128, it, tid);
                } else {
                    for (int it = blockIdx.x; it < 1024; it += G) gla_g1_item(lds, Z, (const GAS float*)(ws + WS_GA), GIN(12) + (size_t)e * 16 * 512, GIN(13) + e * 512, (GAS bf16_t*)(ws + WS_AUX), LNP, it, tid);
                }
            } else if (sub == 2 && even) {
                const GAS bf16_t* P1 = (const GAS bf16_t*)(ws + WS_AUX); const GAS bf16_t* P2 = (const GAS bf16_t*)(ws + WS_AUX + 16 * MiB); const GAS float* L1 = (const GAS float*)(ws + WS_AUX + 32 * MiB); const GAS float* L2 = L1 + (size_t)M * 8;
                attn_run<true>(lds, Z, 4, blockIdx.x, (1024 - (int)blockIdx.x + G - 1) / G, G, nullptr, nullptr, P1, P2, L1, L2, tid);
            } else if (sub == 2) {
                gla_scan((GAS bf16_t*)(ws + WS_AUX), LNP, tid, G);
            } else if (sub == 3) {
                for (int it = blockIdx.x; it < 1024; it += G) gla_g3_item(lds, Z, (const GAS float*)(ws + WS_GA), GIN(12) + (size_t)e * 16 * 512, GIN(13) + e * 512, (const GAS bf16_t*)(ws + WS_AUX), GIN(14) + e * 256, it, tid);
            } else if (sub == 4 || sub == 7) {
                if (sub == 4) {
                    constexpr int I_GU = 8 * (GU_N / 128), I_DN = (FF / 128) * 8;
                    const GAS float* wg = GIN(16) + (size_t)L * D * FF; const GAS float* wu = GIN(17) + (size_t)L * D * FF; const GAS float* wd = GIN(20) + (size_t)L * FF * D;
                    for (int it = blockIdx.x; it < I_GU + I_DN; it += G) {
                        if (it < I_GU) conv_block_item(lds, wg, wu, FF, D, GU_N, GIN(2) + (size_t)L * D, WGU, 2, it, tid);
                        else conv_block_item(lds, wd, nullptr, D, FF, D, nullptr, WDN, 0, it - I_GU, tid);
                    }
                    __syncthreads();
                }
                pg8::StaticOrder S; S.init(M, D, G, (int)blockIdx.x);
                if (sub == 7) {
                    const GAS float* cw = GIN(18) + (size_t)L * 3 * FF; Unit fu;
                    for (int i = 0; S.next(i, fu); ++i) {
                        const int pm = fu.pm; if ((pm & 15) == 0) continue;
                        for (int idx = tid; idx < 2 * FF; idx += NWAVES * 64) {
                            const int j = idx / FF, c = idx % FF;
                            const float h1 = HALO[((size_t)(pm - 1) * 2 + 1) * FF + c], h0 = HALO[((size_t)(pm - 1) * 2 + 0) * FF + c];
                            float pre = FIXP[((size_t)pm * 2 + j) * FF + c];
                            if (j == 0) pre += cw[FF + c] * h1 + cw[c] * h0; else pre += cw[c] * h1;
                            Z[(size_t)(pm * 256 + j) * FF + c] = (bf16_t)f2bf(silu_f(pre) * FIXU[((size_t)pm * 2 + j) * FF + c]);
                        }
                    }
                    asm volatile("s_waitcnt vmcnt(0)" ::: "memory"); __syncthreads();
                }
                pg8::Gemm g;
                if (sub == 7) g = pg8::Gemm{(const bf16_t*)Z, (const bf16_t*)WDN, M, D, FF, FF};
                else if (even) g = pg8::Gemm{(const bf16_t*)Z, (const bf16_t*)(ws + WS_WMIX + OFF_EVOUT) + (size_t)e * D * D, M, D, D, EV_N};
                else g = pg8::Gemm{(const bf16_t*)(Z + 1024), (const bf16_t*)(ws + WS_WMIX + OFF_ODOUT) + (size_t)e * D * D, M, D, D, OD_N};
                const GAS float* xin = (L == 0 && sub == 4) ? GIN(0) : (const GAS float*)X;
                EpiRes E{xin, X, XB, RSQ};
                pg8::gemm_phase<EpiRes>(lds, g, S, E, tid);
            } else if (sub == 5) {
                pg8::StaticOrder S; S.init(M, GU_N, G, (int)blockIdx.x);
                pg8::Gemm g{(const bf16_t*)XB, (const bf16_t*)WGU, M, GU_N, D, D};
                stage_rstd(lds, RSQ, tid, 0);
                {
                    const GAS float* cw = GIN(18) + (size_t)L * 3 * FF; const GAS float* cb = GIN(19) + (size_t)L * FF; Unit pu;
                    for (int i = 0; S.next(i, pu); ++i) { const int arr = tid >> 7, j = tid & 127; ((LAS float*)(lds + PAR_OFF))[i * 512 + tid] = (arr < 3) ? cw[arr * FF + 128 * pu.pn + j] : cb[128 * pu.pn + j]; }
                }
                __syncthreads();
                EpiF1 E{Z, (const LAS float*)(lds + RSTD_OFF), (const LAS float*)(lds + PAR_OFF), HALO, FIXP, FIXU, (LAS float*)(lds + LDSX_OFF)};
                pg8::gemm_phase<EpiF1>(lds, g, S, E, tid);
            }
        }
    }
}

extern "C" void kernel_launch(void* const* d_in, const int* in_sizes, int n_in, void* d_out, int out_size, void* d_ws, size_t ws_size, hipStream_t stream) {
    static int grid = 0;
    if (grid == 0) {
        if (n_in != 21 || out_size != M * D || ws_size < WS_END) { fprintf(stderr, "kernel_launch: unexpected shapes (n_in %d out %d ws %zu)\n", n_in, out_size, ws_size); grid = -1; return; }
        int dev = 0, cus = 0, per_cu = 0;
        hipGetDevice(&dev); hipDeviceGetAttribute(&cus, hipDeviceAttributeMultiprocessorCount, dev);
        hipFuncSetAttribute((const void*)mega, hipFuncAttributeMaxDynamicSharedMemorySize, LDS_BYTES);
        hipOccupancyMaxActiveBlocksPerMultiprocessor(&per_cu, (const void*)mega, NWAVES * 64, LDS_BYTES);
        (void)hipGetLastError();
        if (per_cu < 1) per_cu = 1;
        if (per_cu > 1) per_cu = 1;
        grid = cus * per_cu;
        fprintf(stderr, "kernel_launch: grid %d (cus %d), ws %zu\n", grid, cus, ws_size);
    }
    if (grid < 0) return;
    hipMemsetAsync((char*)d_ws + WS_CTL, 0, CTL_ZERO_BYTES, stream);
    Args a{};
    for (int i = 0; i < 21; ++i) a.in[i] = (const float*)d_in[i];
    a.out = (float*)d_out; a.ws = (unsigned char*)d_ws;
    a.ph_lo = 0; a.ph_hi = NPHASE; a.li = 0;
    void* kargs[] = {&a};
    hipError_t le = hipLaunchCooperativeKernel((const void*)mega, dim3(grid), dim3(NWAVES * 64), kargs, LDS_BYTES, stream);
    if (le != hipSuccess) fprintf(stderr, "cooperative launch failed: %s\n", hipGetErrorString(le));
}
```

Baseline: 2.375 ms.

## Group GLA chunks per block, prefetch residual into accumulators, overlap weight conversion

The residual GEMM epilogue now preloads the residual input into the accumulators through a new per-epilogue init hook, so the global read is issued before the MMA loop instead of in the epilogue. The GLA chunk-state pass now handles four consecutive chunks per work item, carrying the running state in registers. It also writes decay-scaled Q/K once, so the later pass no longer recomputes the decays, and the scan shrinks to 16 steps per head. In even layers, blocks left with fewer GEMM tiles convert the FFN weights right after the input projection, filling the tail imbalance. These raise register pressure and add bf16 rounding of scaled Q/K, and item counts per phase drop to 256, which may leave CUs idle.

```diff
diff --git a/kernel.hip b/kernel.hip
--- a/kernel.hip
+++ b/kernel.hip
@@ -101,14 +101,7 @@
     Unit cur, nxt; int ui = 0;
     if (!S.next(0, cur)) return;
     f32x4 acc[2][2][4][2];
-#pragma unroll
-    for (int a = 0; a < 2; ++a)
-#pragma unroll
-        for (int b = 0; b < 2; ++b)
-#pragma unroll
-            for (int m = 0; m < 4; ++m)
-#pragma unroll
-                for (int n = 0; n < 2; ++n) acc[a][b][m][n] = (f32x4){0.f, 0.f, 0.f, 0.f};
+    E.init(acc, cur, wr, wc, fr, fq);
     bf16x8 At[4][2], B0[2][2], B1[2][2];
     const char* cA = (const char*)g.A + (size_t)cur.pm * tstepA; const char* cB = (const char*)g.Bt + (size_t)cur.pn * tstepB;
     PG8_STAGE(PG8_SB(0, 0), cB, voffB); PG8_STAGE(PG8_SB(0, 1), cB + hstepB, voffB); PG8_STAGE(PG8_SA(0, 0), cA, voffA); PG8_STAGE(PG8_SA(0, 1), cA + hstepA, voffA);
@@ -136,14 +129,7 @@
         if (wr == 0) PG8_BAR;
         E(acc, cur, wr, wc, fr, fq);
         if (!has_next) break;
-#pragma unroll
-        for (int a = 0; a < 2; ++a)
-#pragma unroll
-            for (int b = 0; b < 2; ++b)
-#pragma unroll
-                for (int m = 0; m < 4; ++m)
-#pragma unroll
-                    for (int n = 0; n < 2; ++n) acc[a][b][m][n] = (f32x4){0.f, 0.f, 0.f, 0.f};
+        E.init(acc, nxt, wr, wc, fr, fq);
         cur = nxt; cA = nA; cB = nB; ++ui;
         if (wr == 1) PG8_BAR;
     }
@@ -183,6 +169,16 @@
 }
 
 struct EpiEvenIn {
+    __device__ __forceinline__ void init(f32x4 (&acc)[2][2][4][2], const Unit&, int, int, int, int) const {
+#pragma unroll
+        for (int a = 0; a < 2; ++a)
+#pragma unroll
+            for (int b = 0; b < 2; ++b)
+#pragma unroll
+                for (int m = 0; m < 4; ++m)
+#pragma unroll
+                    for (int n = 0; n < 2; ++n) acc[a][b][m][n] = (f32x4){0.f, 0.f, 0.f, 0.f};
+    }
     GAS bf16_t* Z; const LAS float* rstd; GAS float* lnp; const LAS float* qkg;
     __device__ __forceinline__ void operator()(const f32x4 (&acc)[2][2][4][2], const Unit& u, int wr, int wc, int fr, int fq) const {
         asm volatile("" : "+v"(fr), "+v"(fq));
@@ -235,6 +231,16 @@
 };
 
 struct EpiOddIn {
+    __device__ __forceinline__ void init(f32x4 (&acc)[2][2][4][2], const Unit&, int, int, int, int) const {
+#pragma unroll
+        for (int a = 0; a < 2; ++a)
+#pragma unroll
+            for (int b = 0; b < 2; ++b)
+#pragma unroll
+                for (int m = 0; m < 4; ++m)
+#pragma unroll
+                    for (int n = 0; n < 2; ++n) acc[a][b][m][n] = (f32x4){0.f, 0.f, 0.f, 0.f};
+    }
     GAS bf16_t* Z; const LAS float* rstd;
     __device__ __forceinline__ void operator()(const f32x4 (&acc)[2][2][4][2], const Unit& u, int wr, int wc, int fr, int fq) const {
         asm volatile("" : "+v"(fr), "+v"(fq));
@@ -262,6 +268,17 @@
 
 struct EpiRes {
     const GAS float* xin; GAS float* xout; GAS bf16_t* xb; GAS float* rsq;
+    __device__ __forceinline__ void init(f32x4 (&acc)[2][2][4][2], const Unit& u, int wr, int wc, int fr, int fq) const {
+        const int rowb = u.pm * 256 + wr * 64 + fr;
+#pragma unroll
+        for (int ai = 0; ai < 2; ++ai)
+#pragma unroll
+            for (int m = 0; m < 4; ++m) {
+                const size_t off = (size_t)(rowb + ai * 128 + m * 16) * D + u.pn * 256 + 32 * wc + 8 * fq;
+#pragma unroll
+                for (int bj = 0; bj < 2; ++bj) { acc[ai][bj][m][0] = *(const GAS f32x4*)(xin + off + 128 * bj); acc[ai][bj][m][1] = *(const GAS f32x4*)(xin + off + 128 * bj + 4); }
+            }
+    }
     __device__ __forceinline__ void operator()(const f32x4 (&acc)[2][2][4][2], const Unit& u, int wr, int wc, int fr, int fq) const {
         asm volatile("" : "+v"(fr), "+v"(fq));
         const int rowb = u.pm * 256 + wr * 64 + fr;
@@ -273,7 +290,7 @@
                 float ss = 0.f;
 #pragma unroll
                 for (int bj = 0; bj < 2; ++bj) {
-                    const f32x4 o0 = *(const GAS f32x4*)(xin + off + 128 * bj) + acc[ai][bj][m][0], o1 = *(const GAS f32x4*)(xin + off + 128 * bj + 4) + acc[ai][bj][m][1];
+                    const f32x4 o0 = acc[ai][bj][m][0], o1 = acc[ai][bj][m][1];
                     *(GAS f32x4*)(xout + off + 128 * bj) = o0; *(GAS f32x4*)(xout + off + 128 * bj + 4) = o1;
                     *(GAS u32x4*)(xb + off + 128 * bj) = pack8(o0, o1);
                     ss += dot4(o0) + dot4(o1);
@@ -287,6 +304,16 @@
 #define DPP_MOV(old, src, ctrl, bc) __builtin_bit_cast(float, __builtin_amdgcn_update_dpp(__builtin_bit_cast(int, (float)(old)), __builtin_bit_cast(int, (float)(src)), (ctrl), 0xf, 0xf, (bc)))
 
 struct EpiF1 {
+    __device__ __forceinline__ void init(f32x4 (&acc)[2][2][4][2], const Unit&, int, int, int, int) const {
+#pragma unroll
+        for (int a = 0; a < 2; ++a)
+#pragma unroll
+            for (int b = 0; b < 2; ++b)
+#pragma unroll
+                for (int m = 0; m < 4; ++m)
+#pragma unroll
+                    for (int n = 0; n < 2; ++n) acc[a][b][m][n] = (f32x4){0.f, 0.f, 0.f, 0.f};
+    }
     GAS bf16_t* H; const LAS float* rstd; const LAS float* par; GAS float* halo; GAS float* fixp; GAS float* fixu; LAS float* ldsx;
     __device__ __forceinline__ void operator()(const f32x4 (&acc)[2][2][4][2], const Unit& u, int wr, int wc, int fr, int fq) const {
         asm volatile("" : "+v"(fr), "+v"(fq));
@@ -779,76 +806,130 @@
     for (int p = 0; p < 4; ++p) { const int idx = p * 512 + tid, t = idx >> 5, ch = idx & 31;
         *(LAS u32x4*)(vl + t * GL_VSTR + 16 * ch) = *(const GAS u32x4*)(Z + (m0 + t) * OD_N + 1024 + 256 * h + 8 * ch); }
 }
-__device__ __forceinline__ void gla_g1_item(LAS unsigned char* lds, const GAS bf16_t* Z, const GAS float* GA, const GAS float* w_a2, const GAS float* b_a, GAS bf16_t* KVT, GAS float* DEC, const int item, const int tid) {
+constexpr int G1_DEC = G1_V + 64 * GL_VSTR;
+__device__ __forceinline__ void gla_g1_group(LAS unsigned char* lds, const GAS bf16_t* Z, const GAS float* GA, const GAS float* w_a2, const GAS float* b_a, GAS bf16_t* KVT, GAS float* DCC, GAS float* DG, GAS bf16_t* QK, const int item, const int tid) {
     const int lane = tid & 63, w = __builtin_amdgcn_readfirstlane(tid >> 6), fr = lane & 15, g = lane >> 4;
-    const int bh = item >> 6, n = item & 63, h = bh & 3; const size_t m0 = (size_t)(bh >> 2) * SEQ + 64 * n;
-    float bl[2][8], tot[2];
-    gla_decay(lds, GA, w_a2, b_a, h, m0, tid, bl, tot);
+    const int bh = item >> 4, grp = item & 15, h = bh & 3; const size_t mbase = (size_t)(bh >> 2) * SEQ + 256 * grp;
     const int kp = tid & 63, s8 = tid >> 6;
-    {
+    LAS float* gal = (LAS float*)(lds + GL_GAL); LAS float* seg = (LAS float*)(lds + GL_SEG); LAS float* decs = (LAS float*)(lds + G1_DEC);
+    float wa[2][16], ba[2];
+#pragma unroll
+    for (int c = 0; c < 2; ++c) {
+#pragma unroll
+        for (int j = 0; j < 16; ++j) wa[c][j] = w_a2[j * 512 + 128 * h + 2 * kp + c];
+        ba[c] = b_a[128 * h + 2 * kp + c]; }
+    f32x4 acc[16];
+#pragma unroll
+    for (int vt = 0; vt < 16; ++vt) acc[vt] = (f32x4){0.f, 0.f, 0.f, 0.f};
+    float cum[2] = {0.f, 0.f};
+    const int qq = fr >> 2, pp = fr & 3;
+    f32x4 pga = (f32x4){0.f, 0.f, 0.f, 0.f};
+    if (tid < 256) pga = *(const GAS f32x4*)(GA + mbase * 16 + 4 * tid);
+    for (int cc = 0; cc < 4; ++cc) {
+        const size_t m0 = mbase + 64 * cc; const int chunk = bh * 64 + 4 * grp + cc;
+        if (tid < 256) *(LAS f32x4*)(gal + 4 * tid) = pga;
+        unsigned qraw[8], kraw[8];
+#pragma unroll
+        for (int i = 0; i < 8; ++i) { const GAS bf16_t* zr = Z + (m0 + 8 * s8 + i) * OD_N + 128 * h + 2 * kp; qraw[i] = *(const GAS unsigned*)zr; kraw[i] = *(const GAS unsigned*)(zr + 512); }
+        __syncthreads();
+        if (cc < 3 && tid < 256) pga = *(const GAS f32x4*)(GA + (m0 + 64) * 16 + 4 * tid);
+        float bl[2][8], run[2] = {0.f, 0.f};
+#pragma unroll
+        for (int i = 0; i < 8; ++i) {
+            const LAS f32x4* gr = (const LAS f32x4*)(gal + (8 * s8 + i) * 16);
+            const f32x4 g0 = gr[0], g1 = gr[1], g2 = gr[2], g3 = gr[3];
+#pragma unroll
+            for (int c = 0; c < 2; ++c) {
+                float x = ba[c];
+#pragma unroll
+                for (int j = 0; j < 4; ++j) x += g0[j] * wa[c][j] + g1[j] * wa[c][4 + j] + g2[j] * wa[c][8 + j] + g3[j] * wa[c][12 + j];
+                const float ls = fminf(x, 0.f) - __logf(1.0f + __expf(-fabsf(x)));
+                run[c] += ls * (1.0f / 16.0f); bl[c][i] = run[c];
+            }
+        }
+        *(LAS f32x2*)(seg + s8 * 128 + 2 * kp) = (f32x2){run[0], run[1]};
+        __syncthreads();
+        float pre[2] = {0.f, 0.f}, tot[2] = {0.f, 0.f};
+#pragma unroll
+        for (int q = 0; q < 8; ++q) { const f32x2 sv = *(const LAS f32x2*)(seg + q * 128 + 2 * kp); if (q < s8) { pre[0] += sv.x; pre[1] += sv.y; } tot[0] += sv.x; tot[1] += sv.y; }
         float ks[2][8];
 #pragma unroll
         for (int i = 0; i < 8; ++i) {
-            const unsigned kk = *(const GAS unsigned*)(Z + (m0 + 8 * s8 + i) * OD_N + 512 + 128 * h + 2 * kp);
-            ks[0][i] = bf2f((unsigned short)(kk & 0xffffu)) * __expf(tot[0] - bl[0][i]); ks[1][i] = bf2f((unsigned short)(kk >> 16)) * __expf(tot[1] - bl[1][i]);
+            const float b0 = bl[0][i] + pre[0], b1 = bl[1][i] + pre[1];
+            const float k0 = bf2f((unsigned short)(kraw[i] & 0xffffu)), k1 = bf2f((unsigned short)(kraw[i] >> 16));
+            ks[0][i] = k0 * __expf(tot[0] - b0); ks[1][i] = k1 * __expf(tot[1] - b1);
+            GAS bf16_t* qr = QK + (m0 + 8 * s8 + i) * 1024 + 128 * h + 2 * kp;
+            *(GAS unsigned*)qr = cvt_pk_bf16(bf2f((unsigned short)(qraw[i] & 0xffffu)) * __expf(b0), bf2f((unsigned short)(qraw[i] >> 16)) * __expf(b1));
+            *(GAS unsigned*)(qr + 512) = cvt_pk_bf16(k0 * __expf(-b0), k1 * __expf(-b1));
         }
 #pragma unroll
         for (int c = 0; c < 2; ++c)
             *(LAS u32x4*)(lds + GL_A + (2 * kp + c) * G1_KSSTR + 16 * s8) = pack8((f32x4){ks[c][0], ks[c][1], ks[c][2], ks[c][3]}, (f32x4){ks[c][4], ks[c][5], ks[c][6], ks[c][7]});
-        if (s8 == 0) *(GAS f32x2*)(DEC + (size_t)item * 128 + 2 * kp) = (f32x2){__expf(tot[0]), __expf(tot[1])};
-    }
-    gla_stage_v(lds + G1_V, Z, h, m0, tid);
-    __syncthreads();
-    const LAS unsigned char* ar = lds + GL_A + (16 * w + fr) * G1_KSSTR + 16 * g;
-    const bf16x8 a0 = *(const LAS bf16x8*)ar, a1 = *(const LAS bf16x8*)(ar + 64);
-    const int qq = fr >> 2, pp = fr & 3;
-    const LAS unsigned char* vb = lds + G1_V + (8 * g + qq) * GL_VSTR + 8 * pp;
-    GAS bf16_t* outp = KVT + (size_t)item * 32768 + (size_t)fr * 128 + 16 * w + 4 * g;
-#pragma unroll
-    for (int vt = 0; vt < 16; ++vt) {
-        f32x4 c = (f32x4){0.f, 0.f, 0.f, 0.f};
-        c = __builtin_amdgcn_mfma_f32_16x16x32_bf16(a0, tr_pair(vb + 32 * vt, vb + 4 * GL_VSTR + 32 * vt), c, 0, 0, 0);
-        c = __builtin_amdgcn_mfma_f32_16x16x32_bf16(a1, tr_pair(vb + 32 * GL_VSTR + 32 * vt, vb + 36 * GL_VSTR + 32 * vt), c, 0, 0, 0);
-        u32x2 o; o.x = cvt_pk_bf16(c[0], c[1]); o.y = cvt_pk_bf16(c[2], c[3]);
-        *(GAS u32x2*)(outp + (size_t)vt * 16 * 128) = o;
-    }
-    __syncthreads();
-}
-__device__ __forceinline__ void gla_scan(GAS bf16_t* KVT, const GAS float* DEC, const int tid, const int G) {
+        gla_stage_v(lds + G1_V, Z, h, m0, tid);
+        if (s8 == 0) {
+            *(LAS f32x2*)(decs + 2 * kp) = (f32x2){__expf(tot[0]), __expf(tot[1])};
+            *(GAS f32x2*)(DCC + (size_t)chunk * 128 + 2 * kp) = (f32x2){__expf(cum[0]), __expf(cum[1])};
+        }
+        cum[0] += tot[0]; cum[1] += tot[1];
+        __syncthreads();
+        const LAS unsigned char* ar = lds + GL_A + (16 * w + fr) * G1_KSSTR + 16 * g;
+        const bf16x8 a0 = *(const LAS bf16x8*)ar, a1 = *(const LAS bf16x8*)(ar + 64);
+        const f32x4 dcv = *(const LAS f32x4*)(decs + 16 * w + 4 * g);
+        const LAS unsigned char* vb = lds + G1_V + (8 * g + qq) * GL_VSTR + 8 * pp;
+        GAS bf16_t* outp = KVT + (size_t)chunk * 32768 + (size_t)fr * 128 + 16 * w + 4 * g;
+#pragma unroll
+        for (int vt = 0; vt < 16; ++vt) {
+            f32x4 c = acc[vt];
+            if (cc > 0) { u32x2 o; o.x = cvt_pk_bf16(c[0], c[1]); o.y = cvt_pk_bf16(c[2], c[3]); *(GAS u32x2*)(outp + (size_t)vt * 16 * 128) = o; }
+            c = c * dcv;
+            c = __builtin_amdgcn_mfma_f32_16x16x32_bf16(a0, tr_pair(vb + 32 * vt, vb + 4 * GL_VSTR + 32 * vt), c, 0, 0, 0);
+            c = __builtin_amdgcn_mfma_f32_16x16x32_bf16(a1, tr_pair(vb + 32 * GL_VSTR + 32 * vt, vb + 36 * GL_VSTR + 32 * vt), c, 0, 0, 0);
+            acc[vt] = c;
+        }
+        __syncthreads();
+    }
+    {
+        GAS bf16_t* outp = KVT + (size_t)(bh * 64 + 4 * grp) * 32768 + (size_t)fr * 128 + 16 * w + 4 * g;
+#pragma unroll
+        for (int vt = 0; vt < 16; ++vt) { u32x2 o; o.x = cvt_pk_bf16(acc[vt][0], acc[vt][1]); o.y = cvt_pk_bf16(acc[vt][2], acc[vt][3]); *(GAS u32x2*)(outp + (size_t)vt * 16 * 128) = o; }
+        if (s8 == 0) *(GAS f32x2*)(DG + (size_t)item * 128 + 2 * kp) = (f32x2){__expf(cum[0]), __expf(cum[1])};
+    }
+}
+__device__ __forceinline__ void gla_scan(GAS bf16_t* KVT, const GAS float* DG, const int tid, const int G) {
     for (int gid = blockIdx.x * (NWAVES * 64) + tid; gid < 16 * 8192; gid += G * NWAVES * 64) {
         const int bh = gid >> 13, off = (gid & 8191) * 4, k4 = gid & 31;
-        GAS bf16_t* p = KVT + (size_t)bh * 64 * 32768 + off; const GAS float* dp = DEC + (size_t)bh * 64 * 128 + 4 * k4;
+        GAS bf16_t* p = KVT + (size_t)bh * 64 * 32768 + off; const GAS float* dp = DG + (size_t)bh * 16 * 128 + 4 * k4;
         f32x4 S = (f32x4){0.f, 0.f, 0.f, 0.f};
-        for (int n0 = 0; n0 < 64; n0 += 8) {
-            u32x2 kv[8]; f32x4 dc[8];
-#pragma unroll
-            for (int i = 0; i < 8; ++i) { kv[i] = *(const GAS u32x2*)(p + (size_t)(n0 + i) * 32768); dc[i] = *(const GAS f32x4*)(dp + (n0 + i) * 128); }
-#pragma unroll
-            for (int i = 0; i < 8; ++i) {
-                u32x2 o; o.x = cvt_pk_bf16(S[0], S[1]); o.y = cvt_pk_bf16(S[2], S[3]);
-                *(GAS u32x2*)(p + (size_t)(n0 + i) * 32768) = o;
-                S[0] = dc[i][0] * S[0] + bf2f((unsigned short)(kv[i].x & 0xffffu)); S[1] = dc[i][1] * S[1] + bf2f((unsigned short)(kv[i].x >> 16));
-                S[2] = dc[i][2] * S[2] + bf2f((unsigned short)(kv[i].y & 0xffffu)); S[3] = dc[i][3] * S[3] + bf2f((unsigned short)(kv[i].y >> 16));
-            }
-        }
-    }
-}
-__device__ __forceinline__ void gla_g3_item(LAS unsigned char* lds, GAS bf16_t* Z, const GAS float* GA, const GAS float* w_a2, const GAS float* b_a, const GAS bf16_t* KVT, const GAS float* head_g, const int item, const int tid) {
+        u32x2 kv[16]; f32x4 dc[16];
+#pragma unroll
+        for (int i = 0; i < 16; ++i) { kv[i] = *(const GAS u32x2*)(p + (size_t)(4 * i) * 32768); dc[i] = *(const GAS f32x4*)(dp + i * 128); }
+#pragma unroll
+        for (int i = 0; i < 16; ++i) {
+            u32x2 o; o.x = cvt_pk_bf16(S[0], S[1]); o.y = cvt_pk_bf16(S[2], S[3]);
+            *(GAS u32x2*)(p + (size_t)(4 * i) * 32768) = o;
+            S[0] = dc[i][0] * S[0] + bf2f((unsigned short)(kv[i].x & 0xffffu)); S[1] = dc[i][1] * S[1] + bf2f((unsigned short)(kv[i].x >> 16));
+            S[2] = dc[i][2] * S[2] + bf2f((unsigned short)(kv[i].y & 0xffffu)); S[3] = dc[i][3] * S[3] + bf2f((unsigned short)(kv[i].y >> 16));
+        }
+    }
+}
+__device__ __forceinline__ void gla_g3_group(LAS unsigned char* lds, GAS bf16_t* Z, const GAS bf16_t* QK, const GAS bf16_t* KVT, const GAS float* DCC, const GAS float* head_g, const int gitem, const int tid) {
     const int lane = tid & 63, w = __builtin_amdgcn_readfirstlane(tid >> 6), fr = lane & 15, g = lane >> 4;
-    const int bh = item >> 6, n = item & 63, h = bh & 3; const size_t m0 = (size_t)(bh >> 2) * SEQ + 64 * n;
-    float bl[2][8], tot[2];
-    gla_decay(lds, GA, w_a2, b_a, h, m0, tid, bl, tot);
-    const int kp = tid & 63, s8 = tid >> 6;
-#pragma unroll
-    for (int i = 0; i < 8; ++i) {
-        const int t = 8 * s8 + i;
-        const unsigned qv = *(const GAS unsigned*)(Z + (m0 + t) * OD_N + 128 * h + 2 * kp), kv = *(const GAS unsigned*)(Z + (m0 + t) * OD_N + 512 + 128 * h + 2 * kp);
-        const float e0 = __expf(bl[0][i]), e1 = __expf(bl[1][i]), f0 = __expf(-bl[0][i]), f1 = __expf(-bl[1][i]);
-        *(LAS unsigned*)(lds + GL_A + t * G3_QSTR + 4 * kp) = cvt_pk_bf16(bf2f((unsigned short)(qv & 0xffffu)) * e0, bf2f((unsigned short)(qv >> 16)) * e1);
-        *(LAS unsigned*)(lds + G3_KT + t * G3_QSTR + 4 * kp) = cvt_pk_bf16(bf2f((unsigned short)(kv & 0xffffu)) * f0, bf2f((unsigned short)(kv >> 16)) * f1);
-    }
-    gla_stage_v(lds + G3_V, Z, h, m0, tid);
-    __syncthreads();
+    const int bh = gitem >> 4, grp = gitem & 15, h = bh & 3; const size_t mbase = (size_t)(bh >> 2) * SEQ + 256 * grp;
+    const int qq = fr >> 2, pp = fr & 3;
+    u32x4 pq[2], pk_[2], pv[4];
+#define G3_LOAD(m0_) do { _Pragma("unroll") for (int p = 0; p < 2; ++p) { const int idx = p * 512 + tid, t = idx >> 4, ch = idx & 15; const GAS bf16_t* src = QK + ((m0_) + t) * 1024 + 128 * h + 8 * ch; pq[p] = *(const GAS u32x4*)src; pk_[p] = *(const GAS u32x4*)(src + 512); } \
+        _Pragma("unroll") for (int p = 0; p < 4; ++p) { const int idx = p * 512 + tid, t = idx >> 5, ch = idx & 31; pv[p] = *(const GAS u32x4*)(Z + ((m0_) + t) * OD_N + 1024 + 256 * h + 8 * ch); } } while (0)
+    G3_LOAD(mbase);
+    for (int cc = 0; cc < 4; ++cc) {
+    const size_t m0 = mbase + 64 * cc; const int item = bh * 64 + 4 * grp + cc;
+#pragma unroll
+    for (int p = 0; p < 2; ++p) { const int idx = p * 512 + tid, t = idx >> 4, ch = idx & 15;
+        *(LAS u32x4*)(lds + GL_A + t * G3_QSTR + 16 * ch) = pq[p]; *(LAS u32x4*)(lds + G3_KT + t * G3_QSTR + 16 * ch) = pk_[p]; }
+#pragma unroll
+    for (int p = 0; p < 4; ++p) { const int idx = p * 512 + tid, t = idx >> 5, ch = idx & 31; *(LAS u32x4*)(lds + G3_V + t * GL_VSTR + 16 * ch) = pv[p]; }
+    __syncthreads();
+    if (cc < 3) G3_LOAD(m0 + 64);
+    __builtin_amdgcn_sched_barrier(0);
     u32x4 pb[4][2];
 #pragma unroll
     for (int tt = 0; tt < 4; ++tt) {
@@ -871,16 +952,33 @@
         }
         pb[tt][0] = (u32x4){pk[0].x, pk[0].y, pk[1].x, pk[1].y}; pb[tt][1] = (u32x4){pk[2].x, pk[2].y, pk[3].x, pk[3].y};
     }
-    const int qq = fr >> 2, pp = fr & 3;
+    __builtin_amdgcn_sched_barrier(0);
     f32x4 acc[2][4];
     float ssq[4] = {0.f, 0.f, 0.f, 0.f};
 #pragma unroll
     for (int vi = 0; vi < 2; ++vi) {
         const int vt = 2 * w + vi;
+        __builtin_amdgcn_sched_barrier(0);
         bf16x8 sf[4];
-        const GAS bf16_t* sp = KVT + (size_t)item * 32768 + (size_t)(16 * vt + fr) * 128 + 8 * g;
-#pragma unroll
-        for (int ks = 0; ks < 4; ++ks) sf[ks] = *(const GAS bf16x8*)(sp + 32 * ks);
+        {
+            const GAS bf16_t* sp = KVT + (size_t)item * 32768 + (size_t)(16 * vt + fr) * 128 + 8 * g;
+            const GAS bf16_t* gp = KVT + (size_t)(bh * 64 + 4 * grp) * 32768 + (size_t)(16 * vt + fr) * 128 + 8 * g;
+#pragma unroll
+            for (int ks = 0; ks < 4; ++ks) {
+                const u32x4 sg = *(const GAS u32x4*)(gp + 32 * ks);
+                if (cc == 0) sf[ks] = __builtin_bit_cast(bf16x8, sg);
+                else {
+                    const u32x4 sl_ = *(const GAS u32x4*)(sp + 32 * ks);
+                    const f32x4 d0 = *(const GAS f32x4*)(DCC + (size_t)item * 128 + 32 * ks + 8 * g), d1 = *(const GAS f32x4*)(DCC + (size_t)item * 128 + 32 * ks + 8 * g + 4);
+                    u32x4 r;
+                    r.x = cvt_pk_bf16(bf2f((unsigned short)(sl_.x & 0xffffu)) + d0[0] * bf2f((unsigned short)(sg.x & 0xffffu)), bf2f((unsigned short)(sl_.x >> 16)) + d0[1] * bf2f((unsigned short)(sg.x >> 16)));
+                    r.y = cvt_pk_bf16(bf2f((unsigned short)(sl_.y & 0xffffu)) + d0[2] * bf2f((unsigned short)(sg.y & 0xffffu)), bf2f((unsigned short)(sl_.y >> 16)) + d0[3] * bf2f((unsigned short)(sg.y >> 16)));
+                    r.z = cvt_pk_bf16(bf2f((unsigned short)(sl_.z & 0xffffu)) + d1[0] * bf2f((unsigned short)(sg.z & 0xffffu)), bf2f((unsigned short)(sl_.z >> 16)) + d1[1] * bf2f((unsigned short)(sg.z >> 16)));
+                    r.w = cvt_pk_bf16(bf2f((unsigned short)(sl_.w & 0xffffu)) + d1[2] * bf2f((unsigned short)(sg.w & 0xffffu)), bf2f((unsigned short)(sl_.w >> 16)) + d1[3] * bf2f((unsigned short)(sg.w >> 16)));
+                    sf[ks] = __builtin_bit_cast(bf16x8, r);
+                }
+            }
+        }
         const LAS unsigned char* vb = lds + G3_V + (4 * g + qq) * GL_VSTR + 32 * vt + 8 * pp;
         const bf16x8 va = tr_pair(vb, vb + 16 * GL_VSTR), vc = tr_pair(vb + 32 * GL_VSTR, vb + 48 * GL_VSTR);
 #pragma unroll
@@ -916,6 +1014,8 @@
         }
     }
     __syncthreads();
+    }
+#undef G3_LOAD
 }
 __device__ __forceinline__ void ga_group(LAS unsigned char* lds, const GAS bf16_t* XB, const GAS float* RSQ, const GAS bf16_t* WGA, GAS float* GA, const int grp, const int tid) {
     const int lane = tid & 63, w = __builtin_amdgcn_readfirstlane(tid >> 6), fr = lane & 15, g = lane >> 4, tt = w & 3, kh = w >> 2;
@@ -946,7 +1046,7 @@
     extern __shared__ __attribute__((aligned(16))) unsigned char lds_raw[];
     LAS unsigned char* lds = (LAS unsigned char*)lds_raw;
     volatile LAS unsigned* MISC = (volatile LAS unsigned*)(lds + MISC_OFF);
-    const int G = gridDim.x;
+    const int Gk = gridDim.x;
     unsigned* ctl = (unsigned*)(args.ws + WS_CTL);
     for (int u = threadIdx.x; u < (LDS_BYTES - LDSCTL_OFF) / 4; u += NWAVES * 64) ((LAS unsigned*)(lds + LDSCTL_OFF))[u] = 0u;
     __syncthreads();
@@ -962,9 +1062,11 @@
         first = false;
         const __attribute__((address_space(4))) cfp_t* inp = inp0; asm volatile("" : "+s"(inp));
         unsigned char* ws = args.ws; asm volatile("" : "+s"(ws));
+        int G = Gk; asm volatile("" : "+s"(G));
+        int bid = blockIdx.x; asm volatile("" : "+s"(bid));
         int tid = threadIdx.x; asm volatile("" : "+v"(tid));
         const int lane = tid & 63, wave = __builtin_amdgcn_readfirstlane(tid >> 6);
-        const int gw = blockIdx.x * NWAVES + wave, NGW = G * NWAVES;
+        const int gw = bid * NWAVES + wave, NGW = G * NWAVES;
         LAS float* scr = (LAS float*)(lds + wave * 16384);
         GAS float* X = (GAS float*)args.out; asm volatile("" : "+s"(X));
         GAS bf16_t* XB = (GAS bf16_t*)(ws + WS_XB); GAS bf16_t* Z = (GAS bf16_t*)(ws + WS_Z);
@@ -974,18 +1076,18 @@
         if (ph == 0) {
             constexpr int I_EVIN = 8 * (EV_N / 128), I_SQ = 8 * 8, I_ODIN = 8 * (OD_N / 128);
             constexpr int PER = I_EVIN + I_SQ + I_ODIN + I_SQ;
-            for (int it = blockIdx.x; it < 2 * PER; it += G) {
+            for (int it = bid; it < 2 * PER; it += G) {
                 const int e = it / PER; int r = it % PER;
                 if (r < I_EVIN) { conv_block_item(lds, GIN(3) + (size_t)e * D * EV_N, nullptr, EV_N, D, EV_N, GIN(1) + (size_t)(2 * e) * D, (GAS bf16_t*)(ws + WS_WMIX + OFF_EVIN) + (size_t)e * EV_N * D, 1, r, tid); continue; } r -= I_EVIN;
                 if (r < I_SQ) { conv_block_item(lds, GIN(10) + (size_t)e * D * D, nullptr, D, D, D, nullptr, (GAS bf16_t*)(ws + WS_WMIX + OFF_EVOUT) + (size_t)e * D * D, 0, r, tid); continue; } r -= I_SQ;
                 if (r < I_ODIN) { conv_block_item(lds, GIN(11) + (size_t)e * D * OD_NSRC, nullptr, OD_NSRC, D, OD_N, GIN(1) + (size_t)(2 * e + 1) * D, (GAS bf16_t*)(ws + WS_WMIX + OFF_ODIN) + (size_t)e * OD_N * D, 0, r, tid); continue; } r -= I_ODIN;
                 conv_block_item(lds, GIN(15) + (size_t)e * D * D, nullptr, D, D, D, nullptr, (GAS bf16_t*)(ws + WS_WMIX + OFF_ODOUT) + (size_t)e * D * D, 0, r, tid);
             }
-            for (int i = blockIdx.x * (NWAVES * 64) + tid; i < 2 * 8 * 128 * 128; i += G * NWAVES * 64) {
+            for (int i = bid * (NWAVES * 64) + tid; i < 2 * 8 * 128 * 128; i += G * NWAVES * 64) {
                 const int tt = (i >> 7) & 127, ss = i & 127;
                 ((GAS bf16_t*)(ws + WS_SMALLW))[i] = (bf16_t)((ss <= tt) ? f2bf(GIN(6)[i]) : 0u);
             }
-            for (int i = blockIdx.x * (NWAVES * 64) + tid; i < 2 * 16 * 1024; i += G * NWAVES * 64) {
+            for (int i = bid * (NWAVES * 64) + tid; i < 2 * 16 * 1024; i += G * NWAVES * 64) {
                 const int o = i >> 14, j = (i >> 10) & 15, k = i & 1023;
                 ((GAS bf16_t*)(ws + WS_SMALLW + 512 * 1024))[i] = (bf16_t)f2bf(GIN(11)[((size_t)o * D + k) * OD_NSRC + 3072 + j] * GIN(1)[(size_t)(2 * o + 1) * D + k]);
             }
@@ -1005,48 +1107,63 @@
             if (sub == 0) {
                 pg8::StaticOrder S;
                 if (even) {
-                    pg8::Gemm g{(const bf16_t*)XB, (const bf16_t*)(ws + WS_WMIX + OFF_EVIN) + (size_t)e * EV_N * D, M, EV_N, D, D}; S.init(M, EV_N, G, (int)blockIdx.x);
+                    pg8::Gemm g{(const bf16_t*)XB, (const bf16_t*)(ws + WS_WMIX + OFF_EVIN) + (size_t)e * EV_N * D, M, EV_N, D, D}; S.init(M, EV_N, G, bid);
                     stage_rstd(lds, RSQ, tid, 0);
                     if (tid < 128) ((LAS float*)(lds + PAR_OFF))[tid] = (tid < 64) ? GIN(8)[e * 64 + tid] * 0.125f : GIN(9)[e * 64 + tid - 64];
                     __syncthreads();
                     EpiEvenIn E{Z, (const LAS float*)(lds + RSTD_OFF), LNP, (const LAS float*)(lds + PAR_OFF)};
                     pg8::gemm_phase<EpiEvenIn>(lds, g, S, E, tid);
+                    {
+                        Unit tu; int nun = 0; while (S.next(nun, tu)) ++nun;
+                        int nshort = 0, myrank = -1;
+                        const int umax = (640 + G - 1) / G, full = 640 - (umax - 1) * G;
+                        if (umax * G != 640) { nshort = G - full; myrank = (nun < umax) ? (bid - full) : -1; }
+                        if (nshort == 0) { nshort = G; myrank = bid; }
+                        if (myrank >= 0) {
+                            constexpr int I_GU = 8 * (GU_N / 128), I_DN = (FF / 128) * 8;
+                            const GAS float* wg = GIN(16) + (size_t)L * D * FF; const GAS float* wu = GIN(17) + (size_t)L * D * FF; const GAS float* wd = GIN(20) + (size_t)L * FF * D;
+                            for (int it = myrank; it < I_GU + I_DN; it += nshort) {
+                                if (it < I_GU) conv_block_item(lds, wg, wu, FF, D, GU_N, GIN(2) + (size_t)L * D, WGU, 2, it, tid);
+                                else conv_block_item(lds, wd, nullptr, D, FF, D, nullptr, WDN, 0, it - I_GU, tid);
+                            }
+                        }
+                    }
                 } else {
-                    pg8::Gemm g{(const bf16_t*)XB, (const bf16_t*)(ws + WS_WMIX + OFF_ODIN) + (size_t)e * OD_N * D, M, OD_N, D, D}; S.init(M, OD_N, G, (int)blockIdx.x);
+                    pg8::Gemm g{(const bf16_t*)XB, (const bf16_t*)(ws + WS_WMIX + OFF_ODIN) + (size_t)e * OD_N * D, M, OD_N, D, D}; S.init(M, OD_N, G, bid);
                     stage_rstd(lds, RSQ, tid, 0);
                     __syncthreads();
                     EpiOddIn E{Z, (const LAS float*)(lds + RSTD_OFF)};
                     pg8::gemm_phase<EpiOddIn>(lds, g, S, E, tid);
-                    for (int grp = blockIdx.x; grp < M / 64; grp += G) ga_group(lds, XB, RSQ, (const GAS bf16_t*)(ws + WS_SMALLW + 512 * 1024) + (size_t)e * 16 * D, (GAS float*)(ws + WS_GA), grp, tid);
+                    for (int grp = bid; grp < M / 64; grp += G) ga_group(lds, XB, RSQ, (const GAS bf16_t*)(ws + WS_SMALLW + 512 * 1024) + (size_t)e * 16 * D, (GAS float*)(ws + WS_GA), grp, tid);
                 }
             } else if (sub == 1) {
                 if (even) {
                     GAS bf16_t* P1 = (GAS bf16_t*)(ws + WS_AUX); GAS bf16_t* P2 = (GAS bf16_t*)(ws + WS_AUX + 16 * MiB); GAS float* L1 = (GAS float*)(ws + WS_AUX + 32 * MiB); GAS float* L2 = L1 + (size_t)M * 8;
-                    const int cnt = (1024 - (int)blockIdx.x + G - 1) / G;
-                    attn_run<false>(lds, Z, 0, blockIdx.x, cnt, G, P1, L1, nullptr, nullptr, nullptr, nullptr, tid);
-                    attn_run<false>(lds, Z, 2, blockIdx.x, cnt, G, P2, L2, nullptr, nullptr, nullptr, nullptr, tid);
-                    for (int it = blockIdx.x; it < 1024; it += G) gmlp_item(lds, Z, LNP, GIN(4) + e * 512, GIN(5) + e * 512, (const GAS bf16_t*)(ws + WS_SMALLW) + (size_t)e * 8 * 128 * 128, GIN(7) + e * 8 * 128, it, tid);
+                    const int cnt = (1024 - bid + G - 1) / G;
+                    attn_run<false>(lds, Z, 0, bid, cnt, G, P1, L1, nullptr, nullptr, nullptr, nullptr, tid);
+                    attn_run<false>(lds, Z, 2, bid, cnt, G, P2, L2, nullptr, nullptr, nullptr, nullptr, tid);
+                    for (int it = bid; it < 1024; it += G) gmlp_item(lds, Z, LNP, GIN(4) + e * 512, GIN(5) + e * 512, (const GAS bf16_t*)(ws + WS_SMALLW) + (size_t)e * 8 * 128 * 128, GIN(7) + e * 8 * 128, it, tid);
                 } else {
-                    for (int it = blockIdx.x; it < 1024; it += G) gla_g1_item(lds, Z, (const GAS float*)(ws + WS_GA), GIN(12) + (size_t)e * 16 * 512, GIN(13) + e * 512, (GAS bf16_t*)(ws + WS_AUX), LNP, it, tid);
+                    for (int it = bid; it < 256; it += G) gla_g1_group(lds, Z, (const GAS float*)(ws + WS_GA), GIN(12) + (size_t)e * 16 * 512, GIN(13) + e * 512, (GAS bf16_t*)(ws + WS_AUX), LNP, LNP + 131072, XB, it, tid);
                 }
             } else if (sub == 2 && even) {
                 const GAS bf16_t* P1 = (const GAS bf16_t*)(ws + WS_AUX); const GAS bf16_t* P2 = (const GAS bf16_t*)(ws + WS_AUX + 16 * MiB); const GAS float* L1 = (const GAS float*)(ws + WS_AUX + 32 * MiB); const GAS float* L2 = L1 + (size_t)M * 8;
-                attn_run<true>(lds, Z, 4, blockIdx.x, (1024 - (int)blockIdx.x + G - 1) / G, G, nullptr, nullptr, P1, P2, L1, L2, tid);
+                attn_run<true>(lds, Z, 4, bid, (1024 - bid + G - 1) / G, G, nullptr, nullptr, P1, P2, L1, L2, tid);
             } else if (sub == 2) {
-                gla_scan((GAS bf16_t*)(ws + WS_AUX), LNP, tid, G);
+                gla_scan((GAS bf16_t*)(ws + WS_AUX), LNP + 131072, tid, G);
             } else if (sub == 3) {
-                for (int it = blockIdx.x; it < 1024; it += G) gla_g3_item(lds, Z, (const GAS float*)(ws + WS_GA), GIN(12) + (size_t)e * 16 * 512, GIN(13) + e * 512, (const GAS bf16_t*)(ws + WS_AUX), GIN(14) + e * 256, it, tid);
+                for (int it = bid; it < 256; it += G) gla_g3_group(lds, Z, XB, (const GAS bf16_t*)(ws + WS_AUX), LNP, GIN(14) + e * 256, it, tid);
             } else if (sub == 4 || sub == 7) {
-                if (sub == 4) {
+                if (sub == 4 && !even) {
                     constexpr int I_GU = 8 * (GU_N / 128), I_DN = (FF / 128) * 8;
                     const GAS float* wg = GIN(16) + (size_t)L * D * FF; const GAS float* wu = GIN(17) + (size_t)L * D * FF; const GAS float* wd = GIN(20) + (size_t)L * FF * D;
-                    for (int it = blockIdx.x; it < I_GU + I_DN; it += G) {
+                    for (int it = bid; it < I_GU + I_DN; it += G) {
                         if (it < I_GU) conv_block_item(lds, wg, wu, FF, D, GU_N, GIN(2) + (size_t)L * D, WGU, 2, it, tid);
                         else conv_block_item(lds, wd, nullptr, D, FF, D, nullptr, WDN, 0, it - I_GU, tid);
                     }
                     __syncthreads();
                 }
-                pg8::StaticOrder S; S.init(M, D, G, (int)blockIdx.x);
+                pg8::StaticOrder S; S.init(M, D, G, bid);
                 if (sub == 7) {
                     const GAS float* cw = GIN(18) + (size_t)L * 3 * FF; Unit fu;
                     for (int i = 0; S.next(i, fu); ++i) {
@@ -1069,7 +1186,7 @@
                 EpiRes E{xin, X, XB, RSQ};
                 pg8::gemm_phase<EpiRes>(lds, g, S, E, tid);
             } else if (sub == 5) {
-                pg8::StaticOrder S; S.init(M, GU_N, G, (int)blockIdx.x);
+                pg8::StaticOrder S; S.init(M, GU_N, G, bid);
                 pg8::Gemm g{(const bf16_t*)XB, (const bf16_t*)WGU, M, GU_N, D, D};
                 stage_rstd(lds, RSQ, tid, 0);
                 {
```

New measurement: 2.242 ms. 5.6% less time.
